# Optimization experiments

Measured on AMD Instinct MI355X. Metric: run time of the kernel, lower is better.

## Reference

```python
"""Two layers of a hybrid diffusion / flow-matching trunk with parallel head groups.

Each layer: adaLN-modulated sandwich RMSNorm around (1) a token-mixing sub-layer whose
mixing width is split into four head groups fed by ONE combined input projection
(A: multi-head latent attention, B: windowed GQA with sink logits, C: bidirectional
gated DeltaNet, D: centred Hyena order-2 long convolution), outputs concatenated into ONE
output projection; (2) a squared-ReLU MLP. Context tokens form an un-noised prefix: they
are modulated by c_ctx and read only context tokens; latent tokens read context + latent.

Inputs: x_prompt (BATCH, SEQ, D_MODEL); x_sample (DEC_BATCH, DEC_SEQ, D_MODEL);
cache_mla_ckv (DEC_BATCH, DEPTH, PAST_LEN, MLA_KV_RANK); cache_mla_kpe (DEC_BATCH, DEPTH, PAST_LEN, MLA_ROPE);
cache_swa_k, cache_swa_v (DEC_BATCH, DEPTH, PAST_LEN, SWA_KV_HEADS, SWA_HD);
state_gdn (DEC_BATCH, DEPTH, 2, GDN_HEADS, GDN_DK, GDN_DV) final context scan states (fwd, bwd);
c (DEC_BATCH, D_MODEL); c_ctx (D_MODEL,); weights stacked over DEPTH.

Returns (y_prompt (BATCH, SEQ, D_MODEL), y_sample (DEC_BATCH, DEC_SEQ, D_MODEL),
 new_mla_ckv (BATCH, DEPTH, SEQ, MLA_KV_RANK), new_mla_kpe (BATCH, DEPTH, SEQ, MLA_ROPE),
 new_swa_k (BATCH, DEPTH, SEQ, SWA_KV_HEADS, SWA_HD), new_swa_v (same),
 new_gdn_state (BATCH, DEPTH, 2, GDN_HEADS, GDN_DK, GDN_DV)).
"""
import math
import jax, jax.numpy as jnp
from jax import lax
import numpy as np

D_MODEL = 1024
BATCH = 16
SEQ = 256
DEPTH = 2
DEC_BATCH = 4
DEC_SEQ = 2048
PAST_LEN = 512

GRID_W = 64
GROUP_W = D_MODEL // 4
HEAD_DIM = 64
MLA_HEADS = GROUP_W // HEAD_DIM
MLA_NOPE = 64
MLA_ROPE = 32
MLA_VDIM = HEAD_DIM
MLA_KV_RANK = 128
MLA_QK = MLA_NOPE + MLA_ROPE
SWA_HEADS = GROUP_W // HEAD_DIM
SWA_KV_HEADS = 2
SWA_HD = HEAD_DIM
SWA_WINDOW = 128
SWA_BLOCK = 128
GDN_HEADS = GROUP_W // HEAD_DIM
GDN_DK = HEAD_DIM
GDN_DV = HEAD_DIM
GDN_CONV = 3
GDN_CHUNK = 64
HY_WIDTH = GROUP_W
HY_ORDER = 2
HY_CONV = 3
HY_BANDS = 8
HY_EMB = 1 + 2 * HY_BANDS
HY_FF = 64
D_FF = 4 * D_MODEL
Q_BLOCK = 128
ROPE_BASE = 10000.0
EPS = 1e-6
F32 = jnp.float32
IN_SIZES = (MLA_HEADS * MLA_QK, MLA_KV_RANK, MLA_ROPE,
            SWA_HEADS * SWA_HD, SWA_KV_HEADS * SWA_HD, SWA_KV_HEADS * SWA_HD,
            GDN_HEADS * (2 * GDN_DK + GDN_DV), GDN_HEADS * GDN_DV, 2 * GDN_HEADS, 2 * GDN_HEADS,
            (HY_ORDER + 1) * HY_WIDTH)
IN_COLS = sum(IN_SIZES)
SPLIT_POINTS = tuple(int(s) for s in np.cumsum(IN_SIZES)[:-1])


def rms_norm(x, g):
    xf = x.astype(F32)
    y = xf * lax.rsqrt(jnp.mean(xf * xf, axis=-1, keepdims=True) + EPS)
    return (y * g.astype(F32)).astype(x.dtype)


def l2norm(x):
    xf = x.astype(F32)
    return xf * lax.rsqrt(jnp.sum(xf * xf, axis=-1, keepdims=True) + EPS)


def axial_rope_angles(row, col, dim):
    n_freq = dim // 4
    inv = ROPE_BASE ** (-jnp.arange(n_freq, dtype=F32) / n_freq)
    ang = jnp.concatenate([row.astype(F32)[:, None] * inv, col.astype(F32)[:, None] * inv], axis=-1)
    return jnp.cos(ang), jnp.sin(ang)


def apply_rope(x, cs):
    cos, sin = cs
    xf = x.astype(F32)
    x1, x2 = xf[..., 0::2], xf[..., 1::2]
    c = cos[None, :, None, :]
    s = sin[None, :, None, :]
    return jnp.stack([x1 * c - x2 * s, x1 * s + x2 * c], axis=-1).reshape(x.shape).astype(x.dtype)


def softmax_with_sink(s, sink):
    m = jnp.maximum(jnp.max(s, axis=-1, keepdims=True), sink)
    p = jnp.exp(s - m)
    return p / (jnp.sum(p, axis=-1, keepdims=True) + jnp.exp(sink - m))


def dense_attention(q, k, v, scale, sink):
    B, Lq, H, dq = q.shape
    Hkv = k.shape[2]
    G = H // Hkv
    nb = Lq // Q_BLOCK
    qb = jnp.moveaxis(q.reshape(B, nb, Q_BLOCK, Hkv, G, dq), 1, 0)

    def one_block(qi):
        s = jnp.einsum('bqhgd,bshd->bhgqs', qi, k, preferred_element_type=F32) * scale
        if sink is None:
            p = jax.nn.softmax(s, axis=-1)
        else:
            p = softmax_with_sink(s, sink.astype(F32).reshape(1, Hkv, G, 1, 1))
        return jnp.einsum('bhgqs,bshd->bqhgd', p.astype(v.dtype), v)

    o = lax.map(one_block, qb)
    return jnp.moveaxis(o, 0, 1).reshape(B, Lq, H, v.shape[-1])


def banded_attention(q, k, v, k_ctx, v_ctx, sink):
    B, L, H, d = q.shape
    Hkv = k.shape[2]
    G = H // Hkv
    W = SWA_BLOCK
    nb = L // W
    pad = ((0, 0), (W, W), (0, 0), (0, 0))
    kp = jnp.pad(k, pad)
    vp = jnp.pad(v, pad)
    idx = jnp.arange(nb)[:, None] * W + jnp.arange(3 * W)[None, :]
    kb = kp[:, idx]
    vb = vp[:, idx]
    qb = q.reshape(B, nb, W, Hkv, G, d)
    scale = d ** -0.5
    s_loc = jnp.einsum('bnqhgd,bnshd->bnhgqs', qb, kb, preferred_element_type=F32) * scale
    qpos = jnp.arange(L).reshape(nb, W)
    kpos = idx - W
    valid = (kpos[:, None, :] >= 0) & (kpos[:, None, :] < L) & (jnp.abs(qpos[:, :, None] - kpos[:, None, :]) <= SWA_WINDOW)
    s_loc = jnp.where(valid[None, :, None, None], s_loc, -jnp.inf)
    s_ctx = jnp.einsum('bnqhgd,bshd->bnhgqs', qb, k_ctx, preferred_element_type=F32) * scale
    s = jnp.concatenate([s_loc, s_ctx], axis=-1)
    p = softmax_with_sink(s, sink.astype(F32).reshape(1, 1, Hkv, G, 1, 1)).astype(v.dtype)
    o = (jnp.einsum('bnhgqs,bnshd->bnqhgd', p[..., :3 * W], vb)
         + jnp.einsum('bnhgqs,bshd->bnqhgd', p[..., 3 * W:], v_ctx))
    return o.reshape(B, L, H, d)


def short_conv(x, w):
    K, C = w.shape
    return lax.conv_general_dilated(x, w.astype(x.dtype)[:, None, :], window_strides=(1,),
                                    padding=[(K // 2, K // 2)],
                                    dimension_numbers=('NWC', 'WIO', 'NWC'),
                                    feature_group_count=C)


def gated_delta_chunked(q, k, v, g_log, beta, s0):
    B, L, H, dk = k.shape
    dv = v.shape[-1]
    C = GDN_CHUNK
    n = L // C
    f = lambda t: t.astype(F32).reshape(B, n, C, H, -1).transpose(1, 0, 3, 2, 4)
    q_, k_, v_ = f(q), f(k), f(v)
    g_ = g_log.astype(F32).reshape(B, n, C, H).transpose(1, 0, 3, 2)
    b_ = beta.astype(F32).reshape(B, n, C, H).transpose(1, 0, 3, 2)
    decay = jnp.cumsum(g_, axis=-1)
    tri = jnp.tril(jnp.ones((C, C), dtype=bool))
    tri_strict = jnp.tril(jnp.ones((C, C), dtype=bool), -1)
    diff = decay[..., :, None] - decay[..., None, :]
    gam = jnp.where(tri, jnp.exp(jnp.where(tri, diff, 0.0)), 0.0)
    kb = k_ * b_[..., None]
    a = jnp.where(tri_strict, jnp.einsum('nbhcd,nbhsd->nbhcs', kb, k_) * gam, 0.0)
    rhs = jnp.concatenate([v_ * b_[..., None], kb * jnp.exp(decay)[..., None]], axis=-1)
    sol = lax.linalg.triangular_solve(a + jnp.eye(C, dtype=F32), rhs, left_side=True, lower=True,
                                      unit_diagonal=True)
    u_v, w = sol[..., :dv], sol[..., dv:]
    attn_qk = jnp.einsum('nbhcd,nbhsd->nbhcs', q_, k_) * gam
    q_dec = q_ * jnp.exp(decay)[..., None]
    k_tail = k_ * jnp.exp(decay[..., -1:] - decay)[..., None]
    tail = jnp.exp(decay[..., -1])

    def step(S, xs):
        uv_c, w_c, aqk_c, qd_c, kt_c, tl_c = xs
        u = uv_c - jnp.einsum('bhck,bhkv->bhcv', w_c, S)
        o = jnp.einsum('bhck,bhkv->bhcv', qd_c, S) + jnp.einsum('bhcs,bhsv->bhcv', aqk_c, u)
        S = S * tl_c[..., None, None] + jnp.einsum('bhck,bhcv->bhkv', kt_c, u)
        return S, o

    s_final, o = lax.scan(step, s0.astype(F32), (u_v, w, attn_qk, q_dec, k_tail, tail))
    return o.transpose(1, 0, 3, 2, 4).reshape(B, L, H, dv), s_final


def gdn_mixer(gqkv, gz, ga, gb, P, s0_f, s0_b):
    B, L, _ = gqkv.shape
    qkv = jax.nn.silu(short_conv(gqkv, P['gdn_conv']))
    q, k, v = jnp.split(qkv, 3, axis=-1)
    q = l2norm(q.reshape(B, L, GDN_HEADS, GDN_DK)) * (GDN_DK ** -0.5)
    k = l2norm(k.reshape(B, L, GDN_HEADS, GDN_DK))
    v = v.reshape(B, L, GDN_HEADS, GDN_DV)
    a = ga.reshape(B, L, 2, GDN_HEADS).astype(F32)
    b = gb.reshape(B, L, 2, GDN_HEADS).astype(F32)
    g_log = -jnp.exp(P['gdn_a_log'].astype(F32)) * jax.nn.softplus(a + P['gdn_dt_bias'].astype(F32))
    beta = jax.nn.sigmoid(b)
    o_f, s_f = gated_delta_chunked(q, k, v, g_log[:, :, 0], beta[:, :, 0], s0_f)
    flip = lambda t: jnp.flip(t, axis=1)
    o_b, s_b = gated_delta_chunked(flip(q), flip(k), flip(v), flip(g_log[:, :, 1]), flip(beta[:, :, 1]), s0_b)
    o = o_f + flip(o_b)
    o = rms_norm(o, P['gdn_norm']) * jax.nn.silu(gz.reshape(B, L, GDN_HEADS, GDN_DV).astype(F32))
    return o.reshape(B, L, GDN_HEADS * GDN_DV), s_f, s_b


def hyena_filters(L, P):
    t = jnp.arange(L, dtype=F32)
    t01 = t / max(L - 1, 1)
    w = 2.0 * math.pi * t / L
    bands = jnp.linspace(1e-4, HY_BANDS - 1, HY_BANDS, dtype=F32)
    feats = jnp.concatenate([t01[:, None], jnp.cos(w[:, None] * bands), -jnp.sin(w[:, None] * bands)], axis=-1)
    freq = P['hy_freq'].astype(F32)
    h = jnp.sin(freq[0] * (feats @ P['hy_w1'].astype(F32) + P['hy_b1'].astype(F32)))
    h = jnp.sin(freq[1] * (h @ P['hy_w2'].astype(F32) + P['hy_b2'].astype(F32)))
    h = h @ P['hy_w3'].astype(F32)
    dist = jnp.abs(t - (L // 2)) / (L / 2)
    h = h * jnp.exp(-dist[:, None] * jnp.abs(P['hy_decay'].astype(F32)))
    return jnp.transpose(h.reshape(L, HY_ORDER, HY_WIDTH), (1, 0, 2))


def long_conv_centred(u, h, bias):
    L = u.shape[1]
    uf = jnp.fft.rfft(u.astype(F32), n=2 * L, axis=1)
    hf = jnp.fft.rfft(h, n=2 * L, axis=0)
    y = jnp.fft.irfft(uf * hf[None], n=2 * L, axis=1)[:, L // 2: L // 2 + L]
    return y + u.astype(F32) * bias.astype(F32)


def hyena_mixer(hu, P):
    L = hu.shape[1]
    u = short_conv(hu, P['hy_conv'])
    v, x1, x2 = jnp.split(u.astype(F32), 3, axis=-1)
    filt = hyena_filters(L, P)
    z = x1 * long_conv_centred(v, filt[0], P['hy_bias'][0])
    return x2 * long_conv_centred(z, filt[1], P['hy_bias'][1])


def project(h, w_in):
    return jnp.split(jnp.einsum('bld,de->ble', h, w_in), SPLIT_POINTS, axis=-1)


def mla_expand(ckv, kpe, w_ukv):
    B, L, _ = ckv.shape
    kv = jnp.einsum('blr,re->ble', ckv, w_ukv).reshape(B, L, MLA_HEADS, MLA_NOPE + MLA_VDIM)
    k = jnp.concatenate([kv[..., :MLA_NOPE], jnp.broadcast_to(kpe[:, :, None, :], (B, L, MLA_HEADS, MLA_ROPE))], axis=-1)
    return k, kv[..., MLA_NOPE:]


def merge_heads(o_a, o_b, o_c, o_d, w_out, dtype):
    B, L = o_a.shape[:2]
    o = jnp.concatenate([t.reshape(B, L, -1).astype(dtype) for t in (o_a, o_b, o_c, o_d)], axis=-1)
    return jnp.einsum('ble,ed->bld', o, w_out)


def mixer_context(h, P):
    B, L, _ = h.shape
    mq, ckv, kpe, sq, sk, sv, gqkv, gz, ga, gb, hu = project(h, P['w_in'])
    ckv = rms_norm(ckv, P['mla_kv_norm'])
    k_a, v_a = mla_expand(ckv, kpe, P['mla_w_ukv'])
    o_a = dense_attention(mq.reshape(B, L, MLA_HEADS, MLA_QK), k_a, v_a, MLA_QK ** -0.5, None)
    k_b = sk.reshape(B, L, SWA_KV_HEADS, SWA_HD)
    v_b = sv.reshape(B, L, SWA_KV_HEADS, SWA_HD)
    o_b = dense_attention(sq.reshape(B, L, SWA_HEADS, SWA_HD), k_b, v_b, SWA_HD ** -0.5, P['swa_sink'])
    zero = jnp.zeros((B, GDN_HEADS, GDN_DK, GDN_DV), F32)
    o_c, s_f, s_b = gdn_mixer(gqkv, gz, ga, gb, P, zero, zero)
    o_d = hyena_mixer(hu, P)
    out = merge_heads(o_a, o_b, o_c, o_d, P['w_out'], h.dtype)
    return out, (ckv, kpe, k_b, v_b, jnp.stack([s_f, s_b], axis=1))


def mixer_latent(h, P, rope_a, rope_b, ctx):
    B, L, _ = h.shape
    ckv_c, kpe_c, k_c, v_c, st = ctx
    mq, ckv, kpe, sq, sk, sv, gqkv, gz, ga, gb, hu = project(h, P['w_in'])
    ckv = rms_norm(ckv, P['mla_kv_norm'])
    kpe = apply_rope(kpe[:, :, None, :], rope_a)[:, :, 0, :]
    q_a = mq.reshape(B, L, MLA_HEADS, MLA_QK)
    q_a = jnp.concatenate([q_a[..., :MLA_NOPE], apply_rope(q_a[..., MLA_NOPE:], rope_a)], axis=-1)
    k_lat, v_lat = mla_expand(ckv, kpe, P['mla_w_ukv'])
    k_ctx, v_ctx = mla_expand(ckv_c, kpe_c, P['mla_w_ukv'])
    o_a = dense_attention(q_a, jnp.concatenate([k_lat, k_ctx], axis=1),
                          jnp.concatenate([v_lat, v_ctx], axis=1), MLA_QK ** -0.5, None)
    q_b = apply_rope(sq.reshape(B, L, SWA_HEADS, SWA_HD), rope_b)
    k_b = apply_rope(sk.reshape(B, L, SWA_KV_HEADS, SWA_HD), rope_b)
    v_b = sv.reshape(B, L, SWA_KV_HEADS, SWA_HD)
    o_b = banded_attention(q_b, k_b, v_b, k_c, v_c, P['swa_sink'])
    o_c, _, _ = gdn_mixer(gqkv, gz, ga, gb, P, st[:, 0], st[:, 1])
    o_d = hyena_mixer(hu, P)
    return merge_heads(o_a, o_b, o_c, o_d, P['w_out'], h.dtype), None


def trunk_layer(x, cond, P, mixer):
    mod = jnp.einsum('bd,de->be', jax.nn.silu(cond), P['w_ada']) + P['b_ada']
    sh1, sc1, gt1, sh2, sc2, gt2 = jnp.split(mod[:, None, :], 6, axis=-1)
    h = rms_norm(x, P['g_pre_mix']) * (1.0 + sc1) + sh1
    o, extra = mixer(h)
    x = x + gt1 * rms_norm(o, P['g_post_mix'])
    h = rms_norm(x, P['g_pre_mlp']) * (1.0 + sc2) + sh2
    m = jnp.einsum('blf,fd->bld', jnp.square(jax.nn.relu(jnp.einsum('bld,df->blf', h, P['mlp_w1']))), P['mlp_w2'])
    x = x + gt2 * rms_norm(m, P['g_post_mlp'])
    return x, extra


def setup_inputs(seed: int = 0) -> dict:
    key = jax.random.key(seed)
    ks = jax.random.split(key, 36)
    D = D_MODEL

    def nrm(i, shape, scale):
        return jax.random.normal(ks[i], shape, F32) * scale

    def unif(i, shape, lo, hi):
        return jax.random.uniform(ks[i], shape, F32, lo, hi)

    dt = jnp.exp(unif(22, (DEPTH, 2, GDN_HEADS), math.log(1e-3), math.log(1e-1)))
    return {
        'x_prompt': nrm(0, (BATCH, SEQ, D), 1.0),
        'x_sample': nrm(1, (DEC_BATCH, DEC_SEQ, D), 1.0),
        'cache_mla_ckv': nrm(2, (DEC_BATCH, DEPTH, PAST_LEN, MLA_KV_RANK), 1.0),
        'cache_mla_kpe': nrm(3, (DEC_BATCH, DEPTH, PAST_LEN, MLA_ROPE), 1.0),
        'cache_swa_k': nrm(4, (DEC_BATCH, DEPTH, PAST_LEN, SWA_KV_HEADS, SWA_HD), 1.0),
        'cache_swa_v': nrm(5, (DEC_BATCH, DEPTH, PAST_LEN, SWA_KV_HEADS, SWA_HD), 1.0),
        'state_gdn': nrm(6, (DEC_BATCH, DEPTH, 2, GDN_HEADS, GDN_DK, GDN_DV), 0.1),
        'c': nrm(7, (DEC_BATCH, D), 1.0),
        'c_ctx': nrm(8, (D,), 1.0),
        'w_ada': nrm(9, (DEPTH, D, 6 * D), 0.5 * D ** -0.5),
        'b_ada': nrm(10, (DEPTH, 6 * D), 0.02),
        'g_pre_mix': 1.0 + nrm(11, (DEPTH, D), 0.05),
        'g_post_mix': 1.0 + nrm(12, (DEPTH, D), 0.05),
        'g_pre_mlp': 1.0 + nrm(13, (DEPTH, D), 0.05),
        'g_post_mlp': 1.0 + nrm(14, (DEPTH, D), 0.05),
        'w_in': nrm(15, (DEPTH, D, IN_COLS), D ** -0.5),
        'w_out': nrm(16, (DEPTH, D, D), D ** -0.5),
        'mla_kv_norm': 1.0 + nrm(17, (DEPTH, MLA_KV_RANK), 0.05),
        'mla_w_ukv': nrm(18, (DEPTH, MLA_KV_RANK, MLA_HEADS * (MLA_NOPE + MLA_VDIM)), MLA_KV_RANK ** -0.5),
        'swa_sink': nrm(19, (DEPTH, SWA_HEADS), 0.5),
        'gdn_conv': nrm(20, (DEPTH, GDN_CONV, GDN_HEADS * (2 * GDN_DK + GDN_DV)), GDN_CONV ** -0.5),
        'gdn_a_log': jnp.log(unif(21, (DEPTH, 2, GDN_HEADS), 1.0, 16.0)),
        'gdn_dt_bias': dt + jnp.log(-jnp.expm1(-dt)),
        'gdn_norm': 1.0 + nrm(23, (DEPTH, GDN_DV), 0.05),
        'hy_conv': nrm(24, (DEPTH, HY_CONV, (HY_ORDER + 1) * HY_WIDTH), HY_CONV ** -0.5),
        'hy_w1': nrm(25, (DEPTH, HY_EMB, HY_FF), HY_EMB ** -0.5),
        'hy_b1': nrm(26, (DEPTH, HY_FF), 0.1),
        'hy_w2': nrm(27, (DEPTH, HY_FF, HY_FF), HY_FF ** -0.5),
        'hy_b2': nrm(28, (DEPTH, HY_FF), 0.1),
        'hy_w3': nrm(29, (DEPTH, HY_FF, HY_ORDER * HY_WIDTH), 0.05 * HY_FF ** -0.5),
        'hy_freq': 1.0 + nrm(30, (DEPTH, 2, HY_FF), 0.1),
        'hy_decay': unif(31, (DEPTH, HY_ORDER * HY_WIDTH), 3.0, 15.0),
        'hy_bias': nrm(32, (DEPTH, HY_ORDER, HY_WIDTH), 0.1),
        'mlp_w1': nrm(33, (DEPTH, D, D_FF), D ** -0.5),
        'mlp_w2': nrm(34, (DEPTH, D_FF, D), D_FF ** -0.5),
    }


def reference(x_prompt, x_sample, cache_mla_ckv, cache_mla_kpe, cache_swa_k, cache_swa_v, state_gdn,
              c, c_ctx, w_ada, b_ada, g_pre_mix, g_post_mix, g_pre_mlp, g_post_mlp, w_in, w_out,
              mla_kv_norm, mla_w_ukv, swa_sink, gdn_conv, gdn_a_log, gdn_dt_bias, gdn_norm,
              hy_conv, hy_w1, hy_b1, hy_w2, hy_b2, hy_w3, hy_freq, hy_decay, hy_bias, mlp_w1, mlp_w2):
    cond_ctx = jnp.broadcast_to(c_ctx[None, :], (x_prompt.shape[0], c_ctx.shape[0]))
    n_lat = x_sample.shape[1]
    rows = n_lat // GRID_W
    row = jnp.repeat(jnp.arange(rows), GRID_W)
    col = jnp.tile(jnp.arange(GRID_W), rows)
    rope_a = axial_rope_angles(row, col, MLA_ROPE)
    rope_b = axial_rope_angles(row, col, SWA_HD)
    xp = x_prompt
    xs = x_sample
    ckv_l, kpe_l, k_l, v_l, st_l = [], [], [], [], []
    for l in range(DEPTH):
        P = dict(w_ada=w_ada[l], b_ada=b_ada[l], g_pre_mix=g_pre_mix[l], g_post_mix=g_post_mix[l],
                 g_pre_mlp=g_pre_mlp[l], g_post_mlp=g_post_mlp[l], w_in=w_in[l], w_out=w_out[l],
                 mla_kv_norm=mla_kv_norm[l], mla_w_ukv=mla_w_ukv[l], swa_sink=swa_sink[l],
                 gdn_conv=gdn_conv[l], gdn_a_log=gdn_a_log[l], gdn_dt_bias=gdn_dt_bias[l],
                 gdn_norm=gdn_norm[l], hy_conv=hy_conv[l], hy_w1=hy_w1[l], hy_b1=hy_b1[l],
                 hy_w2=hy_w2[l], hy_b2=hy_b2[l], hy_w3=hy_w3[l], hy_freq=hy_freq[l],
                 hy_decay=hy_decay[l], hy_bias=hy_bias[l], mlp_w1=mlp_w1[l], mlp_w2=mlp_w2[l])
        xp, new = trunk_layer(xp, cond_ctx, P, lambda h: mixer_context(h, P))
        ckv_l.append(new[0])
        kpe_l.append(new[1])
        k_l.append(new[2])
        v_l.append(new[3])
        st_l.append(new[4])
        ctx = (cache_mla_ckv[:, l], cache_mla_kpe[:, l], cache_swa_k[:, l], cache_swa_v[:, l], state_gdn[:, l])
        xs, _ = trunk_layer(xs, c, P, lambda h: mixer_latent(h, P, rope_a, rope_b, ctx))
    new_mla_ckv = jnp.stack(ckv_l, axis=1)
    new_mla_kpe = jnp.stack(kpe_l, axis=1)
    new_swa_k = jnp.stack(k_l, axis=1)
    new_swa_v = jnp.stack(v_l, axis=1)
    new_gdn_state = jnp.stack(st_l, axis=1)
    return (xp, xs, new_mla_ckv, new_mla_kpe, new_swa_k, new_swa_v, new_gdn_state)
```

## Files before the change

kernel.hip:

```cpp
#include <hip/hip_runtime.h>
#include <hip/hip_cooperative_groups.h>
#include <cstdio>
#include <cstdint>
namespace cg = cooperative_groups;

typedef unsigned short bf16_t;
typedef short bf16x8 __attribute__((ext_vector_type(8)));
typedef float f32x4 __attribute__((ext_vector_type(4)));

#define NT 512
#define EPSV 1e-6f

constexpr int D = 1024, TC = 4096, TL = 8192, T = TC + TL, INC = 2864, INCP = 3072, DFF = 4096;
enum { I_XP = 0, I_XS, I_CCKV, I_CKPE, I_CSK, I_CSV, I_STATE, I_C, I_CCTX, I_WADA, I_BADA, I_GPREMIX, I_GPOSTMIX, I_GPREMLP, I_GPOSTMLP,
       I_WIN, I_WOUT, I_KVNORM, I_WUKV, I_SINK, I_GCONV, I_GALOG, I_GDT, I_GNORM, I_HCONV, I_HW1, I_HB1, I_HW2, I_HB2, I_HW3, I_HFREQ,
       I_HDECAY, I_HBIAS, I_W1, I_W2, N_IN };
constexpr int C_MQ = 0, C_CKV = 384, C_KPE = 512, C_SQ = 544, C_SK = 800, C_SV = 928, C_GQKV = 1056, C_GZ = 1824, C_GA = 2080, C_GB = 2088, C_HU = 2096;
constexpr size_t O_YP = 0, O_YS = (size_t)TC * D, O_CKV = (size_t)T * D, O_KPE = O_CKV + 16 * 2 * 256 * 128, O_SK = O_KPE + 16 * 2 * 256 * 32,
                 O_SV = O_SK + 16 * 2 * 256 * 128, O_ST = O_SV + 16 * 2 * 256 * 128;

constexpr size_t al(size_t x) { return (x + 255) & ~(size_t)255; }
constexpr size_t W_WIN = 0;
constexpr size_t W_WOUT = W_WIN + al((size_t)2 * INCP * D * 2);
constexpr size_t W_W1 = W_WOUT + al((size_t)2 * D * D * 2);
constexpr size_t W_W2 = W_W1 + al((size_t)2 * DFF * D * 2);
constexpr size_t W_WUKV = W_W2 + al((size_t)2 * DFF * D * 2);
constexpr size_t W_CKVC = W_WUKV + al((size_t)2 * 512 * 128 * 2);
constexpr size_t W_KVC = W_CKVC + al((size_t)2 * 2048 * 128 * 2);
constexpr size_t W_KPEC = W_KVC + al((size_t)2 * 2048 * 512 * 2);
constexpr size_t W_KSWC = W_KPEC + al((size_t)2 * 2048 * 32 * 2);
constexpr size_t W_VSWC = W_KSWC + al((size_t)2 * 2048 * 128 * 2);
constexpr size_t W_MODP = W_VSWC + al((size_t)2 * 2048 * 128 * 2);
constexpr size_t W_MOD = W_MODP + al((size_t)16 * 2 * 5 * 6144 * 4);
constexpr size_t W_FILT = W_MOD + al((size_t)2 * 5 * 6144 * 4);
constexpr size_t W_ROPEA = W_FILT + al((size_t)2 * 2304 * 512 * 4);
constexpr size_t W_ROPEB = W_ROPEA + al((size_t)2048 * 16 * 2 * 4);
constexpr size_t W_BAR = W_ROPEB + al((size_t)2048 * 32 * 2 * 4);
constexpr size_t W_H = W_BAR + al(16384);
constexpr size_t W_BIG = W_H + al((size_t)T * D * 2);
constexpr size_t W_PROJ = W_BIG;
constexpr size_t W_CKVN = W_PROJ + al((size_t)T * INC * 2);
constexpr size_t W_KPE = W_CKVN + al((size_t)T * 128 * 2);
constexpr size_t W_QMLA = W_KPE + al((size_t)T * 32 * 2);
constexpr size_t W_QSWA = W_QMLA + al((size_t)T * 384 * 2);
constexpr size_t W_KSWA = W_QSWA + al((size_t)T * 256 * 2);
constexpr size_t W_VSWA = W_KSWA + al((size_t)T * 128 * 2);
constexpr size_t W_GQ = W_VSWA + al((size_t)T * 128 * 2);
constexpr size_t W_GK = W_GQ + al((size_t)T * 256 * 2);
constexpr size_t W_GV = W_GK + al((size_t)T * 256 * 2);
constexpr size_t W_GZ = W_GV + al((size_t)T * 256 * 2);
constexpr size_t W_GG = W_GZ + al((size_t)T * 256 * 2);
constexpr size_t W_GBETA = W_GG + al((size_t)T * 8 * 4);
constexpr size_t W_HV = W_GBETA + al((size_t)T * 8 * 4);
constexpr size_t W_HX1 = W_HV + al((size_t)T * 256 * 2);
constexpr size_t W_HX2 = W_HX1 + al((size_t)T * 256 * 2);
constexpr size_t W_GAQK = W_HX2 + al((size_t)T * 256 * 2);
constexpr size_t W_GKTT = W_GAQK + al((size_t)1536 * 4096 * 2);
constexpr size_t W_GEDEC = W_GKTT + al((size_t)1536 * 4096 * 2);
constexpr size_t W_GTAIL = W_GEDEC + al((size_t)1536 * 64 * 4);
constexpr size_t W_MIX_END = W_GTAIL + al((size_t)1536 * 4);
constexpr size_t W_KVX = W_PROJ;
constexpr size_t W_OF = W_KVX + al((size_t)T * 512 * 2);
constexpr size_t W_OB = W_OF + al((size_t)T * 256 * 2);
constexpr size_t W_YT = W_OB + al((size_t)T * 256 * 2);
constexpr size_t W_GUV = W_YT + al((size_t)T * 256 * 2);
constexpr size_t W_GW = W_GUV + al((size_t)1536 * 4096 * 2);
constexpr size_t W_OVL_END = W_GW + al((size_t)1536 * 4096 * 2);
static_assert(W_OVL_END <= W_CKVN, "overlay overflow");
constexpr size_t W_OP = W_PROJ;
static_assert(W_OP + (size_t)T * D * 4 <= W_CKVN, "OP overflow");
constexpr size_t W_HID = W_BIG;
constexpr size_t W_M = W_HID + al((size_t)T * DFF * 2);
constexpr size_t W_END = (W_M + (size_t)T * D * 4) > W_MIX_END ? (W_M + (size_t)T * D * 4) : W_MIX_END;
static_assert(W_END <= (size_t)256 * 1024 * 1024, "workspace overflow");

struct KP {
    const float* in[N_IN];
    float* out;
    unsigned char* ws;
    int ph_lo, ph_hi;
    int tid, pad;
};

__device__ __forceinline__ float bf2f(bf16_t v) { return __uint_as_float(((unsigned)v) << 16); }
__device__ __forceinline__ bf16_t f2bf(float f) {
    unsigned u = __float_as_uint(f);
    u += 0x7fffu + ((u >> 16) & 1u);
    return (bf16_t)(u >> 16);
}
__device__ __forceinline__ float wave_sum(float v) {
#pragma unroll
    for (int o = 32; o > 0; o >>= 1) v += __shfl_xor(v, o);
    return v;
}
__device__ __forceinline__ float siluf(float x) { return x / (1.f + __expf(-x)); }
__device__ __forceinline__ void unpack8(uint4 w, float* o) {
    o[0] = __uint_as_float(w.x << 16); o[1] = __uint_as_float(w.x & 0xffff0000u);
    o[2] = __uint_as_float(w.y << 16); o[3] = __uint_as_float(w.y & 0xffff0000u);
    o[4] = __uint_as_float(w.z << 16); o[5] = __uint_as_float(w.z & 0xffff0000u);
    o[6] = __uint_as_float(w.w << 16); o[7] = __uint_as_float(w.w & 0xffff0000u);
}
__device__ __forceinline__ int cond_row(int tok) { return tok < TC ? 0 : 1 + ((tok - TC) >> 11); }

template <class TT> __device__ __forceinline__ TT* wsp(const KP& p, size_t off) { return (TT*)(p.ws + off); }

__device__ __forceinline__ void tr_unit(const float* __restrict__ src, bf16_t* __restrict__ dst, int K, int N, int Npad, int kt, int nt, float* lds, int tid_) {
    const int tid = tid_;
#pragma unroll
    for (int i = 0; i < 2; i++) {
        const int c = tid + i * 512, k = c >> 4, n4 = (c & 15) * 4, n = nt * 64 + n4;
        f32x4 v = (f32x4){0.f, 0.f, 0.f, 0.f};
        if (n < N) v = *(const f32x4*)(src + (size_t)(kt * 64 + k) * N + n);
        lds[k * 65 + n4] = v[0]; lds[k * 65 + n4 + 1] = v[1]; lds[k * 65 + n4 + 2] = v[2]; lds[k * 65 + n4 + 3] = v[3];
    }
    __syncthreads();
    {
        const int n = tid >> 3, k8 = (tid & 7) * 8, gn = nt * 64 + n;
        float f[8];
#pragma unroll
        for (int e = 0; e < 8; e++) f[e] = lds[(k8 + e) * 65 + n];
        uint4 w;
        w.x = (unsigned)f2bf(f[0]) | ((unsigned)f2bf(f[1]) << 16); w.y = (unsigned)f2bf(f[2]) | ((unsigned)f2bf(f[3]) << 16);
        w.z = (unsigned)f2bf(f[4]) | ((unsigned)f2bf(f[5]) << 16); w.w = (unsigned)f2bf(f[6]) | ((unsigned)f2bf(f[7]) << 16);
        if (gn < Npad) *(uint4*)(dst + (size_t)gn * K + kt * 64 + k8) = w;
    }
    __syncthreads();
}

__device__ __forceinline__ void ada_unit(const KP& p, int u, float* lds) {
    const int l = u / 192, rem = u % 192, chunk = rem / 12, eb = rem % 12, tid = p.tid, e = eb * 512 + tid;
    if (tid < 320) {
        int r = tid >> 6, d = tid & 63;
        float x = (r == 0) ? p.in[I_CCTX][chunk * 64 + d] : p.in[I_C][(r - 1) * 1024 + chunk * 64 + d];
        lds[r * 64 + d] = x / (1.f + __expf(-x));
    }
    __syncthreads();
    float a0 = 0, a1 = 0, a2 = 0, a3 = 0, a4 = 0;
    const float* w = p.in[I_WADA] + ((size_t)l * 1024 + chunk * 64) * 6144 + e;
#pragma unroll 8
    for (int d = 0; d < 64; d++) {
        float wv = w[(size_t)d * 6144];
        a0 += lds[d] * wv; a1 += lds[64 + d] * wv; a2 += lds[128 + d] * wv; a3 += lds[192 + d] * wv; a4 += lds[256 + d] * wv;
    }
    float* mp = wsp<float>(p, W_MODP) + ((size_t)(chunk * 2 + l) * 5) * 6144 + e;
    mp[0] = a0; mp[6144] = a1; mp[2 * 6144] = a2; mp[3 * 6144] = a3; mp[4 * 6144] = a4;
    __syncthreads();
}

__device__ __forceinline__ void filt_unit(const KP& p, int u, float* lds) {
    const int l = u / 288, tg = u % 288, wid = p.tid >> 6, lane = p.tid & 63;
    const int tglob = tg * 8 + wid;
    int L, j;
    if (tglob < 256) { L = 256; j = tglob; } else { L = 2048; j = tglob - 256; }
    float* h1 = lds + wid * 128;
    float* h2 = h1 + 64;
    const float tj = (float)j;
    const float t01 = tj / (float)(L - 1);
    const float w = 6.283185307179586f * tj / (float)L;
    const float* w1 = p.in[I_HW1] + (size_t)l * 17 * 64;
    float s = t01 * w1[lane];
#pragma unroll
    for (int b = 0; b < 8; b++) {
        float band = 1e-4f + (float)b * ((7.0f - 1e-4f) / 7.0f);
        float a = w * band;
        s += __cosf(a) * w1[(1 + b) * 64 + lane];
        s += -__sinf(a) * w1[(9 + b) * 64 + lane];
    }
    s += p.in[I_HB1][l * 64 + lane];
    h1[lane] = __sinf(p.in[I_HFREQ][(l * 2 + 0) * 64 + lane] * s);
    __syncthreads();
    const float* w2 = p.in[I_HW2] + (size_t)l * 64 * 64;
    float s2 = 0;
#pragma unroll 8
    for (int i = 0; i < 64; i++) s2 += h1[i] * w2[i * 64 + lane];
    s2 += p.in[I_HB2][l * 64 + lane];
    h2[lane] = __sinf(p.in[I_HFREQ][(l * 2 + 1) * 64 + lane] * s2);
    __syncthreads();
    const float* w3 = p.in[I_HW3] + (size_t)l * 64 * 512;
    const float dist = fabsf(tj - (float)(L / 2)) / (float)(L / 2);
    float* stage = lds + 1024 + wid * 512;
#pragma unroll
    for (int m = 0; m < 8; m++) {
        int col = lane + 64 * m;
        float a = 0;
#pragma unroll 8
        for (int i = 0; i < 64; i++) a += h2[i] * w3[i * 512 + col];
        stage[col] = a * __expf(-dist * fabsf(p.in[I_HDECAY][l * 512 + col]));
    }
    __syncthreads();
    {
        const int col = p.tid;
        const int j0 = (tg < 32) ? tg * 8 : tg * 8 - 256;
        const int Lt = (tg < 32) ? 256 : 2048;
        bf16_t* ft = wsp<bf16_t>(p, W_FILT) + (size_t)l * 1179648 + (tg < 32 ? 0 : 131072) + (size_t)col * Lt + j0;
        unsigned w[4];
#pragma unroll
        for (int e = 0; e < 8; e += 2) w[e >> 1] = (unsigned)f2bf(lds[1024 + e * 512 + col]) | ((unsigned)f2bf(lds[1024 + (e + 1) * 512 + col]) << 16);
        *(uint4*)ft = make_uint4(w[0], w[1], w[2], w[3]);
    }
    __syncthreads();
}

__device__ __forceinline__ void cachecvt_unit(const KP& p, int u) {
    const float* src; bf16_t* dst; int Wd; int uu = u;
    if (uu < 128) { src = p.in[I_CCKV]; dst = wsp<bf16_t>(p, W_CKVC); Wd = 128; }
    else if (uu < 160) { uu -= 128; src = p.in[I_CKPE]; dst = wsp<bf16_t>(p, W_KPEC); Wd = 32; }
    else if (uu < 288) { uu -= 160; src = p.in[I_CSK]; dst = wsp<bf16_t>(p, W_KSWC); Wd = 128; }
    else { uu -= 288; src = p.in[I_CSV]; dst = wsp<bf16_t>(p, W_VSWC); Wd = 128; }
#pragma unroll
    for (int i = 0; i < 8; i++) {
        int idx = uu * 4096 + i * 512 + p.tid;
        int per_l = 2048 * Wd;
        int l = idx / per_l, r = idx % per_l, bs = r / Wd, d = r % Wd, b = bs >> 9, s = bs & 511;
        dst[idx] = f2bf(src[((size_t)(b * 2 + l) * 512 + s) * Wd + d]);
    }
}

__device__ __forceinline__ void rope_unit(const KP& p, int u) {
    int idx = u * 512 + p.tid;
    float* ra = wsp<float>(p, W_ROPEA);
    float* rb = wsp<float>(p, W_ROPEB);
    if (idx < 2048 * 16) {
        int t = idx >> 4, pp = idx & 15, row = t >> 6, col = t & 63;
        float inv = __builtin_amdgcn_exp2f(-(float)(pp & 7) * (13.287712379549449f / 8.f));
        float ang = (float)(pp < 8 ? row : col) * inv;
        ra[idx * 2] = __cosf(ang); ra[idx * 2 + 1] = __sinf(ang);
    } else {
        int i2 = idx - 2048 * 16;
        int t = i2 >> 5, pp = i2 & 31, row = t >> 6, col = t & 63;
        float inv = __builtin_amdgcn_exp2f(-(float)(pp & 15) * (13.287712379549449f / 16.f));
        float ang = (float)(pp < 16 ? row : col) * inv;
        rb[i2 * 2] = __cosf(ang); rb[i2 * 2 + 1] = __sinf(ang);
    }
}

enum { EPI_BF16 = 0, EPI_F32 = 1, EPI_RELU2 = 2 };
template <int EPI>
__device__ __forceinline__ void gemm_tile(const bf16_t* __restrict__ A, int lda, const bf16_t* __restrict__ Bt, int ldb, int K, int m0, int n0, int N,
                          void* Cout, int ldc, unsigned char* lds, int tid_) {
    const int tid = tid_, wid = tid >> 6, lane = tid & 63, wr = wid >> 1, wc = wid & 1, fr = lane & 15, fq = lane >> 4;
    unsigned char* As = lds;
    unsigned char* Bs = lds + 256 * 144;
    f32x4 acc[4][4];
#pragma unroll
    for (int m = 0; m < 4; m++)
#pragma unroll
        for (int n = 0; n < 4; n++) acc[m][n] = (f32x4){0.f, 0.f, 0.f, 0.f};
    const int nk = K / 64;
    const int lr = tid >> 3, lkc = tid & 7;
    const bf16_t* ga = A + (size_t)(m0 + lr) * lda + lkc * 8;
    const bf16_t* gb = Bt + (size_t)(n0 + lr) * ldb + lkc * 8;
    uint4 ra0, ra1, ra2, ra3, rb0, rb1;
#define GLOAD(kt_) do { \
    ra0 = *(const uint4*)(ga + (kt_) * 64); ra1 = *(const uint4*)(ga + (size_t)64 * lda + (kt_) * 64); \
    ra2 = *(const uint4*)(ga + (size_t)128 * lda + (kt_) * 64); ra3 = *(const uint4*)(ga + (size_t)192 * lda + (kt_) * 64); \
    rb0 = *(const uint4*)(gb + (kt_) * 64); rb1 = *(const uint4*)(gb + (size_t)64 * ldb + (kt_) * 64); } while (0)
    GLOAD(0);
    for (int kt = 0; kt < nk; kt++) {
        __syncthreads();
        *(uint4*)(As + lr * 144 + lkc * 16) = ra0; *(uint4*)(As + (lr + 64) * 144 + lkc * 16) = ra1;
        *(uint4*)(As + (lr + 128) * 144 + lkc * 16) = ra2; *(uint4*)(As + (lr + 192) * 144 + lkc * 16) = ra3;
        *(uint4*)(Bs + lr * 144 + lkc * 16) = rb0; *(uint4*)(Bs + (lr + 64) * 144 + lkc * 16) = rb1;
        __syncthreads();
        if (kt + 1 < nk) GLOAD(kt + 1);
#pragma unroll
        for (int ks = 0; ks < 2; ks++) {
            bf16x8 a[4], b[4];
#pragma unroll
            for (int m = 0; m < 4; m++) a[m] = *(const bf16x8*)(As + (wr * 64 + m * 16 + fr) * 144 + ks * 64 + fq * 16);
#pragma unroll
            for (int n = 0; n < 4; n++) b[n] = *(const bf16x8*)(Bs + (wc * 64 + n * 16 + fr) * 144 + ks * 64 + fq * 16);
#pragma unroll
            for (int m = 0; m < 4; m++)
#pragma unroll
                for (int n = 0; n < 4; n++) acc[m][n] = __builtin_amdgcn_mfma_f32_16x16x32_bf16(b[n], a[m], acc[m][n], 0, 0, 0);
        }
    }
#pragma unroll
    for (int m = 0; m < 4; m++) {
        const int row = m0 + wr * 64 + m * 16 + fr;
#pragma unroll
        for (int n = 0; n < 4; n++) {
            const int col = n0 + wc * 64 + n * 16 + fq * 4;
            if (col < N) {
                f32x4 v = acc[m][n];
                if (EPI == EPI_F32) {
                    *(f32x4*)((float*)Cout + (size_t)row * ldc + col) = v;
                } else {
                    if (EPI == EPI_RELU2) {
#pragma unroll
                        for (int j = 0; j < 4; j++) { float r = fmaxf(v[j], 0.f); v[j] = r * r; }
                    }
                    uint2 w;
                    w.x = (unsigned)f2bf(v[0]) | ((unsigned)f2bf(v[1]) << 16);
                    w.y = (unsigned)f2bf(v[2]) | ((unsigned)f2bf(v[3]) << 16);
                    *(uint2*)((bf16_t*)Cout + (size_t)row * ldc + col) = w;
                }
            }
        }
    }
    __syncthreads();
}

template <int EPI>
__device__ __forceinline__ void gemm_phase(const bf16_t* A, int lda, const bf16_t* Bt, int ldb, int K, int M, int N, void* C, int ldc, unsigned char* lds, int vb, int nvb, int tid_) {
    const int tm = M / 256, tn = (N + 127) / 128;
    for (int u = vb; u < tm * tn; u += nvb) {
        int pm = u % tm, pn = u / tm;
        gemm_tile<EPI>(A, lda, Bt, ldb, K, pm * 256, pn * 128, N, C, ldc, lds, tid_);
    }
}


namespace pg8 {
#define PG8_LAS __attribute__((address_space(3)))
typedef unsigned u32x4 __attribute__((ext_vector_type(4)));
constexpr int BM = 256, BK = 64, HALF = 128, HTB = HALF * BK * 2, STAGE_BYTES = 8 * HTB, NXCD = 8, WGM = 8;
__device__ __forceinline__ int lds_byte(int r, int c) { const int st = (r >> 4) * 2 + (c >> 5), rr = r & 15, cc = c & 31, ob = rr * 64 + cc * 2; return st * 1024 + (ob ^ (((ob >> 9) & 1) << 5)); }
__device__ __forceinline__ void stage_rc(int b, int& R, int& C) { const int st = b / 1024, sb = b % 1024, swz = sb ^ (((sb >> 9) & 1) << 5); R = (st >> 1) * 16 + swz / 64; C = (st & 1) * 32 + (swz % 64) / 2; }
__device__ __forceinline__ int perm32(int rho) { const int n = rho >> 4, i = rho & 15; return 8 * (i >> 2) + 4 * n + (i & 3); }
struct Unit { int pm, pn; };
struct Gemm { const bf16_t* A; const bf16_t* Bt; int M, N, K; };
struct StaticOrder {
    int nM, nN, nwg, G, c;
    __device__ void init(int M, int N, int G_, int c_) { nM = M / BM; nN = N / BM; nwg = nM * nN; G = G_; c = c_; }
    __device__ bool next(int i, Unit& u) const {
        const long L = (long)i * G + c; if (L >= nwg) return false;
        int wgid = (int)L; { const int q = nwg / NXCD, r = nwg % NXCD, xcd = wgid % NXCD, off = wgid / NXCD; wgid = (xcd < r ? xcd * (q + 1) : r * (q + 1) + (xcd - r) * q) + off; }
        const int nig = WGM * nN, gid = wgid / nig, fm = gid * WGM, gsz = (nM - fm) < WGM ? (nM - fm) : WGM;
        u.pm = fm + ((wgid % nig) % gsz); u.pn = (wgid % nig) / gsz; return true;
    }
};
__device__ __forceinline__ unsigned cvt_pk_bf16(float lo, float hi) { unsigned r; asm volatile("v_cvt_pk_bf16_f32 %0, %1, %2" : "=v"(r) : "v"(lo), "v"(hi)); return r; }
struct EpiF32 {
    static constexpr bool PERM = false;
    float* C; int ldc;
    __device__ __forceinline__ void operator()(const f32x4 (&acc)[2][2][4][2], const Unit& u, int wr, int wc, int fr, int fq) const {
        const int row0 = u.pm * BM + wr * 64 + fr, col0 = u.pn * BM + wc * 32 + 4 * fq;
#pragma unroll
        for (int ai = 0; ai < 2; ++ai)
#pragma unroll
            for (int m = 0; m < 4; ++m) { float* rowp = C + (size_t)(row0 + ai * HALF + m * 16) * ldc + col0;
#pragma unroll
                for (int bj = 0; bj < 2; ++bj)
#pragma unroll
                    for (int n = 0; n < 2; ++n) *(f32x4*)(rowp + bj * HALF + n * 16) = acc[ai][bj][m][n]; }
    }
};
template <int ACT  > struct EpiBf16 {
    static constexpr bool PERM = true;
    bf16_t* O; int ldc; int ncols;
    __device__ __forceinline__ void operator()(const f32x4 (&acc)[2][2][4][2], const Unit& u, int wr, int wc, int fr, int fq) const {
        const int row0 = u.pm * BM + wr * 64 + fr, col0 = u.pn * BM + wc * 32 + 8 * fq;
#pragma unroll
        for (int ai = 0; ai < 2; ++ai)
#pragma unroll
            for (int m = 0; m < 4; ++m) { bf16_t* rowp = O + (size_t)(row0 + ai * HALF + m * 16) * ldc + col0;
#pragma unroll
                for (int bj = 0; bj < 2; ++bj) { f32x4 v0 = acc[ai][bj][m][0], v1 = acc[ai][bj][m][1];
                    if (ACT == 1) {
#pragma unroll
                        for (int j = 0; j < 4; ++j) { const float a = fmaxf(v0[j], 0.f), b = fmaxf(v1[j], 0.f); v0[j] = a * a; v1[j] = b * b; } }
                    u32x4 w; w.x = cvt_pk_bf16(v0[0], v0[1]); w.y = cvt_pk_bf16(v0[2], v0[3]); w.z = cvt_pk_bf16(v1[0], v1[1]); w.w = cvt_pk_bf16(v1[2], v1[3]);
                    if (col0 + bj * HALF < ncols) *(u32x4*)(rowp + bj * HALF) = w; } }
    }
};

template <class Epi>
__device__ __forceinline__ void gemm_phase(PG8_LAS unsigned char* lds, const Gemm g, const StaticOrder& S, const Epi& E, const int tid) {
    const int wid = __builtin_amdgcn_readfirstlane(tid >> 6), lane = tid & 63, wr = wid >> 2, wc = wid & 3, fr = lane & 15, fq = lane >> 4;
    const int K = g.K, nt = K / BK;
    unsigned voffA[2], voffB[2];
#pragma unroll
    for (int i = 0; i < 2; ++i) { int R, C; stage_rc(tid * 16 + i * 8192, R, C); const int Rb = Epi::PERM ? ((R & ~31) + perm32(R & 31)) : R;
        voffA[i] = (unsigned)(R * K + C) * 2u; voffB[i] = (unsigned)(Rb * K + C) * 2u; }
    const size_t kstep = (size_t)(BK * 2);
    const size_t hstep = (size_t)HALF * K * 2;
    const size_t tstep = 2 * hstep;
    const unsigned ldsw = (unsigned)wid * 1024u;
    const int aoff = lds_byte(wr * 64 + fr, fq * 8), boff = lds_byte(wc * 32 + fr, fq * 8);
#define PG8_SA(b, h) (((b) * 2 + (h)) * HTB)
#define PG8_SB(b, h) ((4 + (b) * 2 + (h)) * HTB)
#define PG8_STAGE(bufoff, gbase, voff) do { _Pragma("unroll") for (int _i = 0; _i < 2; ++_i) \
        __builtin_amdgcn_global_load_lds((const unsigned*)((const char*)(gbase) + (voff)[_i]), (PG8_LAS unsigned*)(lds + (bufoff) + ldsw + _i * 8192), 16, 0, 0); } while (0)
#define PG8_LDA(dst, b, h) do { _Pragma("unroll") for (int m = 0; m < 4; ++m) _Pragma("unroll") for (int k = 0; k < 2; ++k) dst[m][k] = *(const PG8_LAS bf16x8*)(lds + PG8_SA(b, h) + aoff + m * 2048 + k * 1024); } while (0)
#define PG8_LDB(dst, b, h) do { _Pragma("unroll") for (int n = 0; n < 2; ++n) _Pragma("unroll") for (int k = 0; k < 2; ++k) dst[n][k] = *(const PG8_LAS bf16x8*)(lds + PG8_SB(b, h) + boff + n * 2048 + k * 1024); } while (0)
#define PG8_MMA(ai, bj, At, Bt) do { __builtin_amdgcn_s_setprio(1); _Pragma("unroll") for (int m = 0; m < 4; ++m) _Pragma("unroll") for (int n = 0; n < 2; ++n) _Pragma("unroll") for (int k = 0; k < 2; ++k) \
        acc[ai][bj][m][n] = __builtin_amdgcn_mfma_f32_16x16x32_bf16(Bt[n][k], At[m][k], acc[ai][bj][m][n], 0, 0, 0); __builtin_amdgcn_s_setprio(0); } while (0)
#define PG8_WAIT_V(n) asm volatile("s_waitcnt vmcnt(" #n ")" ::: "memory")
#define PG8_WAIT_L(n) asm volatile("s_waitcnt lgkmcnt(" #n ")" ::: "memory")
#define PG8_BAR __builtin_amdgcn_s_barrier()
#define PG8_SCHED __builtin_amdgcn_sched_barrier(0)
    Unit cur, nxt; int ui = 0;
    if (!S.next(0, cur)) return;
    f32x4 acc[2][2][4][2];
#pragma unroll
    for (int a = 0; a < 2; ++a)
#pragma unroll
        for (int b = 0; b < 2; ++b)
#pragma unroll
            for (int m = 0; m < 4; ++m)
#pragma unroll
                for (int n = 0; n < 2; ++n) acc[a][b][m][n] = (f32x4){0.f, 0.f, 0.f, 0.f};
    bf16x8 At[4][2], B0[2][2], B1[2][2];
    const char* cA = (const char*)g.A + (size_t)cur.pm * tstep; const char* cB = (const char*)g.Bt + (size_t)cur.pn * tstep;
    PG8_STAGE(PG8_SB(0, 0), cB, voffB); PG8_STAGE(PG8_SA(0, 0), cA, voffA); PG8_STAGE(PG8_SB(0, 1), cB + hstep, voffB); PG8_STAGE(PG8_SA(0, 1), cA + hstep, voffA);
    if (wr == 1) PG8_BAR;
    PG8_WAIT_V(4); PG8_BAR;
    PG8_STAGE(PG8_SB(1, 0), cB + kstep, voffB); PG8_STAGE(PG8_SA(1, 0), cA + kstep, voffA); PG8_STAGE(PG8_SB(1, 1), cB + hstep + kstep, voffB);
    PG8_WAIT_V(6); PG8_BAR;
    for (;;) {
        const bool has_next = S.next(ui + 1, nxt);
        const char* nA = has_next ? (const char*)g.A + (size_t)nxt.pm * tstep : cA; const char* nB = has_next ? (const char*)g.Bt + (size_t)nxt.pn * tstep : cB;
        for (int t = 0; t < nt; t += 2) {
            const bool last = (t == nt - 2);
            const char* a1 = cA + (size_t)(t + 1) * kstep;
            const char* a2 = last ? nA : cA + (size_t)(t + 2) * kstep; const char* b2 = last ? nB : cB + (size_t)(t + 2) * kstep;
            const char* a3 = a2 + kstep; const char* b3 = b2 + kstep;
            PG8_LDB(B0, 0, 0); PG8_SCHED; PG8_LDA(At, 0, 0); PG8_STAGE(PG8_SA(1, 1), a1 + hstep, voffA);
            PG8_WAIT_L(8); PG8_BAR; PG8_WAIT_L(0); PG8_MMA(0, 0, At, B0); PG8_BAR; PG8_SCHED;
            PG8_LDB(B1, 0, 1); PG8_STAGE(PG8_SB(0, 0), b2, voffB);
            PG8_BAR; PG8_WAIT_L(0); PG8_MMA(0, 1, At, B1); PG8_BAR;
            PG8_LDA(At, 0, 1); PG8_STAGE(PG8_SA(0, 0), a2, voffA);
            PG8_BAR; PG8_WAIT_L(0); PG8_MMA(1, 0, At, B0); PG8_BAR; PG8_SCHED;
            PG8_STAGE(PG8_SB(0, 1), b2 + hstep, voffB);
            PG8_WAIT_V(6); PG8_BAR; PG8_MMA(1, 1, At, B1); PG8_BAR;
            PG8_LDB(B0, 1, 0); PG8_SCHED; PG8_LDA(At, 1, 0); PG8_STAGE(PG8_SA(0, 1), a2 + hstep, voffA);
            PG8_WAIT_L(8); PG8_BAR; PG8_WAIT_L(0); PG8_MMA(0, 0, At, B0); PG8_BAR; PG8_SCHED;
            PG8_LDB(B1, 1, 1); PG8_STAGE(PG8_SB(1, 0), b3, voffB);
            PG8_BAR; PG8_WAIT_L(0); PG8_MMA(0, 1, At, B1); PG8_BAR;
            PG8_LDA(At, 1, 1); PG8_STAGE(PG8_SA(1, 0), a3, voffA);
            PG8_BAR; PG8_WAIT_L(0); PG8_MMA(1, 0, At, B0); PG8_BAR; PG8_SCHED;
            PG8_STAGE(PG8_SB(1, 1), b3 + hstep, voffB);
            PG8_WAIT_V(6); PG8_BAR; PG8_MMA(1, 1, At, B1); PG8_BAR;
        }
        E(acc, cur, wr, wc, fr, fq);
        if (!has_next) break;
#pragma unroll
        for (int a = 0; a < 2; ++a)
#pragma unroll
            for (int b = 0; b < 2; ++b)
#pragma unroll
                for (int m = 0; m < 4; ++m)
#pragma unroll
                    for (int n = 0; n < 2; ++n) acc[a][b][m][n] = (f32x4){0.f, 0.f, 0.f, 0.f};
        cur = nxt; cA = nA; cB = nB; ++ui;
    }
    PG8_WAIT_V(0);
    if (wr == 0) PG8_BAR;
    PG8_BAR;
#undef PG8_SA
#undef PG8_SB
#undef PG8_STAGE
#undef PG8_LDA
#undef PG8_LDB
#undef PG8_MMA
#undef PG8_WAIT_V
#undef PG8_WAIT_L
#undef PG8_BAR
#undef PG8_SCHED
}
}

template <class Epi>
__device__ __forceinline__ void gemm8_phase(const bf16_t* A, const bf16_t* Bt, int M, int N, int K, const Epi& E, unsigned char* lds, int vb, int nvb, int tid) {
    pg8::Gemm g{A, Bt, M, N, K};
    pg8::StaticOrder S; S.init(M, N, nvb, vb);
    __syncthreads();
    pg8::gemm_phase<Epi>((PG8_LAS unsigned char*)lds, g, S, E, tid);
    __syncthreads();
}

__device__ __forceinline__ void resnorm_phase(const KP& p, const float* xprompt, const float* xsample, const bf16_t* y, const float* g_post, int gate_off, int ly,
                              const float* g_pre, int sc_off, int sh_off, int lh, int vb, int nvb) {
    const int wid = p.tid >> 6, lane = p.tid & 63;
    float* X = p.out;
    bf16_t* H = wsp<bf16_t>(p, W_H);
    const float* MOD = wsp<float>(p, W_MOD);
    for (int u = vb; u < T / 32; u += nvb) {
        const int tok0 = u * 32 + wid * 4;
        const int cr = cond_row(tok0);
        f32x4 xv[4][4];
        uint4 yw[4][2];
#pragma unroll
        for (int r = 0; r < 4; r++) {
            const int tok = tok0 + r;
            const float* xs = xprompt ? (tok < TC ? xprompt + (size_t)tok * D : xsample + (size_t)(tok - TC) * D) : X + (size_t)tok * D;
#pragma unroll
            for (int i = 0; i < 2; i++) {
                xv[r][2 * i] = *(const f32x4*)(xs + i * 512 + lane * 8);
                xv[r][2 * i + 1] = *(const f32x4*)(xs + i * 512 + lane * 8 + 4);
                if (y) yw[r][i] = *(const uint4*)(y + (size_t)tok * D + i * 512 + lane * 8);
            }
        }
        if (y) {
            const float* gate = MOD + (size_t)(ly * 5 + cr) * 6144 + gate_off;
            f32x4 gg[4];
#pragma unroll
            for (int i = 0; i < 2; i++)
#pragma unroll
                for (int hh = 0; hh < 2; hh++) {
                    const f32x4 gp = *(const f32x4*)(g_post + i * 512 + lane * 8 + hh * 4);
                    const f32x4 gt = *(const f32x4*)(gate + i * 512 + lane * 8 + hh * 4);
                    gg[2 * i + hh] = gp * gt;
                }
#pragma unroll
            for (int r = 0; r < 4; r++) {
                float yf[16];
                unpack8(yw[r][0], yf); unpack8(yw[r][1], yf + 8);
                float ss = 0.f;
#pragma unroll
                for (int e = 0; e < 16; e++) ss += yf[e] * yf[e];
                ss = wave_sum(ss);
                const float rs = rsqrtf(ss * (1.f / 1024.f) + EPSV);
#pragma unroll
                for (int q4 = 0; q4 < 4; q4++)
#pragma unroll
                    for (int j = 0; j < 4; j++) xv[r][q4][j] += gg[q4][j] * (yf[q4 * 4 + j] * rs);
            }
        }
        if (y || xprompt) {
#pragma unroll
            for (int r = 0; r < 4; r++)
#pragma unroll
                for (int i = 0; i < 2; i++) {
                    *(f32x4*)(X + (size_t)(tok0 + r) * D + i * 512 + lane * 8) = xv[r][2 * i];
                    *(f32x4*)(X + (size_t)(tok0 + r) * D + i * 512 + lane * 8 + 4) = xv[r][2 * i + 1];
                }
        }
        if (g_pre) {
            const float* sc = MOD + (size_t)(lh * 5 + cr) * 6144 + sc_off;
            const float* sh = MOD + (size_t)(lh * 5 + cr) * 6144 + sh_off;
            f32x4 mm[4], aa[4];
#pragma unroll
            for (int q4 = 0; q4 < 4; q4++) {
                const int co = (q4 >> 1) * 512 + lane * 8 + (q4 & 1) * 4;
                const f32x4 gp = *(const f32x4*)(g_pre + co);
                const f32x4 s1 = *(const f32x4*)(sc + co);
                aa[q4] = *(const f32x4*)(sh + co);
                mm[q4] = gp * (s1 + 1.f);
            }
#pragma unroll
            for (int r = 0; r < 4; r++) {
                float ss = 0.f;
#pragma unroll
                for (int q4 = 0; q4 < 4; q4++) ss += xv[r][q4][0] * xv[r][q4][0] + xv[r][q4][1] * xv[r][q4][1] + xv[r][q4][2] * xv[r][q4][2] + xv[r][q4][3] * xv[r][q4][3];
                ss = wave_sum(ss);
                const float rs = rsqrtf(ss * (1.f / 1024.f) + EPSV);
#pragma unroll
                for (int i = 0; i < 2; i++) {
                    float hv[8];
#pragma unroll
                    for (int j = 0; j < 4; j++) { hv[j] = xv[r][2 * i][j] * rs * mm[2 * i][j] + aa[2 * i][j]; hv[4 + j] = xv[r][2 * i + 1][j] * rs * mm[2 * i + 1][j] + aa[2 * i + 1][j]; }
                    uint4 w;
                    w.x = pg8::cvt_pk_bf16(hv[0], hv[1]); w.y = pg8::cvt_pk_bf16(hv[2], hv[3]); w.z = pg8::cvt_pk_bf16(hv[4], hv[5]); w.w = pg8::cvt_pk_bf16(hv[6], hv[7]);
                    *(uint4*)(H + (size_t)(tok0 + r) * D + i * 512 + lane * 8) = w;
                }
            }
        }
    }
}

__device__ __forceinline__ void tok_decode(int tok, bool& lat, int& b, int& t, int& L) {
    lat = tok >= TC;
    if (!lat) { b = tok >> 8; t = tok & 255; L = 256; } else { const int q = tok - TC; b = q >> 11; t = q & 2047; L = 2048; }
}
__device__ __forceinline__ uint4 pack8(const float* f) {
    uint4 w;
    w.x = pg8::cvt_pk_bf16(f[0], f[1]); w.y = pg8::cvt_pk_bf16(f[2], f[3]); w.z = pg8::cvt_pk_bf16(f[4], f[5]); w.w = pg8::cvt_pk_bf16(f[6], f[7]);
    return w;
}
template <int U, class LD, class CP>
__device__ __forceinline__ void run_task(int nbi, int vb, int nvb, int tid, LD load, CP comp) {
    for (int u0 = vb; u0 < nbi; u0 += nvb * U) {
        if constexpr (U == 1) { auto d0 = load(u0 * NT + tid); comp(u0 * NT + tid, d0); }
        if constexpr (U == 2) {
            const int i0 = u0 * NT + tid, i1 = ((u0 + nvb < nbi) ? u0 + nvb : u0) * NT + tid;
            auto d0 = load(i0); auto d1 = load(i1);
            comp(i0, d0); comp(i1, d1);
        }
        if constexpr (U == 4) {
            const int i0 = u0 * NT + tid, i1 = ((u0 + nvb < nbi) ? u0 + nvb : u0) * NT + tid, i2 = ((u0 + 2 * nvb < nbi) ? u0 + 2 * nvb : u0) * NT + tid,
                      i3 = ((u0 + 3 * nvb < nbi) ? u0 + 3 * nvb : u0) * NT + tid;
            auto d0 = load(i0); auto d1 = load(i1); auto d2 = load(i2); auto d3 = load(i3);
            comp(i0, d0); comp(i1, d1); comp(i2, d2); comp(i3, d3);
        }
    }
}
struct Ld1 { uint4 a; };
struct Ld2 { uint4 a, b; };
struct Ld3 { uint4 a, b, c; };
__device__ __forceinline__ void prep_phase(const KP& p, int l, int vb, int nvb) {
    const int tid = p.tid;
    const bf16_t* PROJ = wsp<bf16_t>(p, W_PROJ);
    const float* RA = wsp<float>(p, W_ROPEA); const float* RB = wsp<float>(p, W_ROPEB);
    {
        const float* cw = p.in[I_GCONV] + (size_t)l * 3 * 768;
        bf16_t* GQ = wsp<bf16_t>(p, W_GQ);
        static_assert(W_GK == W_GQ + (size_t)T * 256 * 2 && W_GV == W_GK + (size_t)T * 256 * 2, "GQ/GK/GV must be contiguous");
        run_task<2>(T * 96 / NT, vb, nvb, tid,
            [&](int idx) __attribute__((always_inline)) { const int tok = idx / 96, grp = idx - tok * 96; bool lat; int b, t, L; tok_decode(tok, lat, b, t, L);
                const bf16_t* s = PROJ + (size_t)tok * INC + C_GQKV + grp * 8; Ld3 d;
                d.b = *(const uint4*)s;
                d.a = (t > 0) ? *(const uint4*)(s - INC) : make_uint4(0u, 0u, 0u, 0u);
                d.c = (t < L - 1) ? *(const uint4*)(s + INC) : make_uint4(0u, 0u, 0u, 0u);
                return d; },
            [&](int idx, const Ld3& d) __attribute__((always_inline)) { const int tok = idx / 96, grp = idx - tok * 96;
                float xp[8], xc[8], xn[8], y[8]; unpack8(d.a, xp); unpack8(d.b, xc); unpack8(d.c, xn);
                float ss = 0.f;
#pragma unroll
                for (int e = 0; e < 8; e++) {
                    const int ch = grp * 8 + e;
                    float v = xp[e] * cw[ch] + xc[e] * cw[768 + ch] + xn[e] * cw[1536 + ch];
                    v = v / (1.f + __expf(-v));
                    y[e] = v; ss += v * v;
                }
                ss += __shfl_xor(ss, 1); ss += __shfl_xor(ss, 2); ss += __shfl_xor(ss, 4);
                if (grp < 64) { const float sc = rsqrtf(ss + EPSV) * (grp < 32 ? 0.125f : 1.f);
#pragma unroll
                    for (int e = 0; e < 8; e++) y[e] *= sc; }
                bf16_t* dst = GQ + (size_t)(grp >> 5) * ((size_t)T * 256) + (size_t)tok * 256 + (grp & 31) * 8;
                *(uint4*)dst = pack8(y); });
    }
    {
        bf16_t* CKVN = wsp<bf16_t>(p, W_CKVN);
        run_task<4>(T * 16 / NT, vb, nvb, tid,
            [&](int idx) __attribute__((always_inline)) { const int tok = idx >> 4, grp = idx & 15; Ld1 d; d.a = *(const uint4*)(PROJ + (size_t)tok * INC + C_CKV + grp * 8); return d; },
            [&](int idx, const Ld1& d) __attribute__((always_inline)) { const int tok = idx >> 4, grp = idx & 15; bool lat; int b, t, L; tok_decode(tok, lat, b, t, L);
                float x[8]; unpack8(d.a, x);
                float ss = 0.f;
#pragma unroll
                for (int e = 0; e < 8; e++) ss += x[e] * x[e];
                ss += __shfl_xor(ss, 1); ss += __shfl_xor(ss, 2); ss += __shfl_xor(ss, 4); ss += __shfl_xor(ss, 8);
                const float rs = rsqrtf(ss * (1.f / 128.f) + EPSV);
                const float* gw = p.in[I_KVNORM] + l * 128 + grp * 8;
#pragma unroll
                for (int e = 0; e < 8; e++) x[e] = x[e] * rs * gw[e];
                *(uint4*)(CKVN + (size_t)tok * 128 + grp * 8) = pack8(x);
                if (!lat) { float* o = p.out + O_CKV + ((size_t)(b * 2 + l) * 256 + t) * 128 + grp * 8;
                    *(f32x4*)o = (f32x4){x[0], x[1], x[2], x[3]}; *(f32x4*)(o + 4) = (f32x4){x[4], x[5], x[6], x[7]}; } });
    }
    {
        run_task<4>(T * 148 / NT, vb, nvb, tid,
            [&](int idx) __attribute__((always_inline)) { const int tok = idx / 148, sg = idx - tok * 148; int col;
                if (sg < 4) col = C_KPE + sg * 8; else if (sg < 52) col = C_MQ + (sg - 4) * 8; else if (sg < 84) col = C_SQ + (sg - 52) * 8;
                else if (sg < 100) col = C_SK + (sg - 84) * 8; else if (sg < 116) col = C_SV + (sg - 100) * 8; else col = C_GZ + (sg - 116) * 8;
                Ld1 d; d.a = *(const uint4*)(PROJ + (size_t)tok * INC + col); return d; },
            [&](int idx, const Ld1& d) __attribute__((always_inline)) { const int tok = idx / 148, sg = idx - tok * 148; bool lat; int b, t, L; tok_decode(tok, lat, b, t, L);
                bf16_t* dst; const float* rope = nullptr; float* cout = nullptr; const size_t ob = (size_t)(b * 2 + l) * 256 + t;
                if (sg < 4) { dst = wsp<bf16_t>(p, W_KPE) + (size_t)tok * 32 + sg * 8; rope = RA + (t * 16 + sg * 4) * 2; cout = p.out + O_KPE + ob * 32 + sg * 8; }
                else if (sg < 52) { const int g2 = sg - 4, part = g2 % 12; dst = wsp<bf16_t>(p, W_QMLA) + (size_t)tok * 384 + g2 * 8; if (part >= 8) rope = RA + (t * 16 + (part - 8) * 4) * 2; }
                else if (sg < 84) { const int g2 = sg - 52; dst = wsp<bf16_t>(p, W_QSWA) + (size_t)tok * 256 + g2 * 8; rope = RB + (t * 32 + (g2 & 7) * 4) * 2; }
                else if (sg < 100) { const int g2 = sg - 84; dst = wsp<bf16_t>(p, W_KSWA) + (size_t)tok * 128 + g2 * 8; rope = RB + (t * 32 + (g2 & 7) * 4) * 2; cout = p.out + O_SK + ob * 128 + g2 * 8; }
                else if (sg < 116) { const int g2 = sg - 100; dst = wsp<bf16_t>(p, W_VSWA) + (size_t)tok * 128 + g2 * 8; cout = p.out + O_SV + ob * 128 + g2 * 8; }
                else { const int g2 = sg - 116; dst = wsp<bf16_t>(p, W_GZ) + (size_t)tok * 256 + g2 * 8; }
                uint4 w = d.a;
                if (lat) {
                    if (rope) {
                        float x[8]; unpack8(d.a, x);
                        const f32x4 c0 = *(const f32x4*)rope, c1 = *(const f32x4*)(rope + 4);
                        float y[8];
                        y[0] = x[0] * c0[0] - x[1] * c0[1]; y[1] = x[0] * c0[1] + x[1] * c0[0];
                        y[2] = x[2] * c0[2] - x[3] * c0[3]; y[3] = x[2] * c0[3] + x[3] * c0[2];
                        y[4] = x[4] * c1[0] - x[5] * c1[1]; y[5] = x[4] * c1[1] + x[5] * c1[0];
                        y[6] = x[6] * c1[2] - x[7] * c1[3]; y[7] = x[6] * c1[3] + x[7] * c1[2];
                        w = pack8(y);
                    }
                } else if (cout) {
                    float x[8]; unpack8(d.a, x);
                    *(f32x4*)cout = (f32x4){x[0], x[1], x[2], x[3]}; *(f32x4*)(cout + 4) = (f32x4){x[4], x[5], x[6], x[7]};
                }
                *(uint4*)dst = w; });
    }
    {
        float* GG = wsp<float>(p, W_GG); float* GBETA = wsp<float>(p, W_GBETA);
        run_task<2>(T / NT, vb, nvb, tid,
            [&](int idx) __attribute__((always_inline)) { Ld2 d; d.a = *(const uint4*)(PROJ + (size_t)idx * INC + C_GA); d.b = *(const uint4*)(PROJ + (size_t)idx * INC + C_GB); return d; },
            [&](int idx, const Ld2& d) __attribute__((always_inline)) { float a[8], bb[8], go[8], bo[8]; unpack8(d.a, a); unpack8(d.b, bb);
#pragma unroll
                for (int e = 0; e < 8; e++) {
                    const float xx = a[e] + p.in[I_GDT][l * 8 + e];
                    const float sp = xx > 20.f ? xx : __logf(1.f + __expf(xx));
                    go[e] = -__expf(p.in[I_GALOG][l * 8 + e]) * sp;
                    bo[e] = 1.f / (1.f + __expf(-bb[e]));
                }
                *(f32x4*)(GG + (size_t)idx * 8) = (f32x4){go[0], go[1], go[2], go[3]}; *(f32x4*)(GG + (size_t)idx * 8 + 4) = (f32x4){go[4], go[5], go[6], go[7]};
                *(f32x4*)(GBETA + (size_t)idx * 8) = (f32x4){bo[0], bo[1], bo[2], bo[3]}; *(f32x4*)(GBETA + (size_t)idx * 8 + 4) = (f32x4){bo[4], bo[5], bo[6], bo[7]}; });
    }
}

template <int D2, bool MASK>
__device__ __forceinline__ void attn_seg(const float* q, float* acc, float& m, float& lsum, const bf16_t* k1, int s1, const bf16_t* k2, int s2,
                                         const bf16_t* v, int sv, int j0, int j1, int tq) {
#pragma unroll 1
    for (int j = j0; j < j1; j += 2) {
        float sa = 0.f, sb = 0.f;
        const bf16_t* kpa = k1 + (size_t)j * s1;
        const bf16_t* kpb = kpa + s1;
#pragma unroll
        for (int c = 0; c < 8; c++) {
            float ka[8], kb[8]; unpack8(*(const uint4*)(kpa + c * 8), ka); unpack8(*(const uint4*)(kpb + c * 8), kb);
#pragma unroll
            for (int e = 0; e < 8; e++) { sa += q[c * 8 + e] * ka[e]; sb += q[c * 8 + e] * kb[e]; }
        }
        if (D2 > 0) {
            const bf16_t* k2a = k2 + (size_t)j * s2;
            const bf16_t* k2b = k2a + s2;
#pragma unroll
            for (int c = 0; c < D2 / 8; c++) {
                float ka[8], kb[8]; unpack8(*(const uint4*)(k2a + c * 8), ka); unpack8(*(const uint4*)(k2b + c * 8), kb);
#pragma unroll
                for (int e = 0; e < 8; e++) { sa += q[64 + c * 8 + e] * ka[e]; sb += q[64 + c * 8 + e] * kb[e]; }
            }
        }
        if (MASK) {
            int dlt = tq - j; if (dlt > 128 || dlt < -128) sa = -1e30f;
            dlt -= 1; if (dlt > 128 || dlt < -128) sb = -1e30f;
        }
        const float mn = fmaxf(m, fmaxf(sa, sb));
        const float alpha = __expf(m - mn);
        const float pa = __expf(sa - mn), pb = __expf(sb - mn);
        lsum = lsum * alpha + pa + pb;
        m = mn;
        const bf16_t* va = v + (size_t)j * sv;
        const bf16_t* vb = va + sv;
#pragma unroll
        for (int c = 0; c < 8; c++) {
            float xa[8], xb[8]; unpack8(*(const uint4*)(va + c * 8), xa); unpack8(*(const uint4*)(vb + c * 8), xb);
#pragma unroll
            for (int e = 0; e < 8; e++) acc[c * 8 + e] = acc[c * 8 + e] * alpha + pa * xa[e] + pb * xb[e];
        }
    }
}

__device__ __forceinline__ void mla_wave(const KP& p, int l, bool lat, int b, int h, int qblk, int lane) {
    const int L = lat ? 2048 : 256, seq0 = lat ? TC + b * 2048 : b * 256;
    const int tq = seq0 + qblk * 64 + lane;
    const bf16_t* QMLA = wsp<bf16_t>(p, W_QMLA);
    const bf16_t* KVX = wsp<bf16_t>(p, W_KVX);
    const bf16_t* KPE = wsp<bf16_t>(p, W_KPE);
    float q[96], acc[64];
    const float scale = 0.10206207261596577f;
#pragma unroll
    for (int c = 0; c < 12; c++) {
        float t8[8]; unpack8(*(const uint4*)(QMLA + (size_t)tq * 384 + h * 96 + c * 8), t8);
#pragma unroll
        for (int e = 0; e < 8; e++) q[c * 8 + e] = t8[e] * scale;
    }
#pragma unroll
    for (int d = 0; d < 64; d++) acc[d] = 0.f;
    float m = -1e30f, lsum = 0.f;
    attn_seg<32, false>(q, acc, m, lsum, KVX + (size_t)seq0 * 512 + h * 128, 512, KPE + (size_t)seq0 * 32, 32, KVX + (size_t)seq0 * 512 + h * 128 + 64, 512, 0, L, 0);
    if (lat) {
        const bf16_t* KVC = wsp<bf16_t>(p, W_KVC) + ((size_t)l * 2048 + b * 512) * 512;
        const bf16_t* KPEC = wsp<bf16_t>(p, W_KPEC) + ((size_t)l * 2048 + b * 512) * 32;
        attn_seg<32, false>(q, acc, m, lsum, KVC + h * 128, 512, KPEC, 32, KVC + h * 128 + 64, 512, 0, 512, 0);
    }
    const float inv = 1.f / lsum;
    bf16_t* O = wsp<bf16_t>(p, W_H) + (size_t)tq * 1024 + h * 64;
#pragma unroll
    for (int c = 0; c < 8; c++) {
        uint4 w;
        w.x = (unsigned)f2bf(acc[c * 8 + 0] * inv) | ((unsigned)f2bf(acc[c * 8 + 1] * inv) << 16);
        w.y = (unsigned)f2bf(acc[c * 8 + 2] * inv) | ((unsigned)f2bf(acc[c * 8 + 3] * inv) << 16);
        w.z = (unsigned)f2bf(acc[c * 8 + 4] * inv) | ((unsigned)f2bf(acc[c * 8 + 5] * inv) << 16);
        w.w = (unsigned)f2bf(acc[c * 8 + 6] * inv) | ((unsigned)f2bf(acc[c * 8 + 7] * inv) << 16);
        *(uint4*)(O + c * 8) = w;
    }
}

__device__ __forceinline__ void swa_wave(const KP& p, int l, bool lat, int b, int h, int qblk, int lane) {
    const int L = lat ? 2048 : 256, seq0 = lat ? TC + b * 2048 : b * 256;
    const int tql = qblk * 64 + lane, tq = seq0 + tql, hk = h >> 1;
    const bf16_t* QSWA = wsp<bf16_t>(p, W_QSWA);
    const bf16_t* KSWA = wsp<bf16_t>(p, W_KSWA);
    const bf16_t* VSWA = wsp<bf16_t>(p, W_VSWA);
    float q[64], acc[64];
#pragma unroll
    for (int c = 0; c < 8; c++) {
        float t8[8]; unpack8(*(const uint4*)(QSWA + (size_t)tq * 256 + h * 64 + c * 8), t8);
#pragma unroll
        for (int e = 0; e < 8; e++) q[c * 8 + e] = t8[e] * 0.125f;
    }
#pragma unroll
    for (int d = 0; d < 64; d++) acc[d] = 0.f;
    float m = p.in[I_SINK][l * 4 + h], lsum = 1.f;
    if (lat) {
        int jlo = qblk * 64 - 128; if (jlo < 0) jlo = 0;
        int jhi = qblk * 64 + 64 + 128; if (jhi > L) jhi = L;
        attn_seg<0, true>(q, acc, m, lsum, KSWA + (size_t)seq0 * 128 + hk * 64, 128, nullptr, 0, VSWA + (size_t)seq0 * 128 + hk * 64, 128, jlo, jhi, tql);
        const bf16_t* KC = wsp<bf16_t>(p, W_KSWC) + ((size_t)l * 2048 + b * 512) * 128 + hk * 64;
        const bf16_t* VC = wsp<bf16_t>(p, W_VSWC) + ((size_t)l * 2048 + b * 512) * 128 + hk * 64;
        attn_seg<0, false>(q, acc, m, lsum, KC, 128, nullptr, 0, VC, 128, 0, 512, 0);
    } else {
        attn_seg<0, false>(q, acc, m, lsum, KSWA + (size_t)seq0 * 128 + hk * 64, 128, nullptr, 0, VSWA + (size_t)seq0 * 128 + hk * 64, 128, 0, L, 0);
    }
    const float inv = 1.f / lsum;
    bf16_t* O = wsp<bf16_t>(p, W_H) + (size_t)tq * 1024 + 256 + h * 64;
#pragma unroll
    for (int c = 0; c < 8; c++) {
        uint4 w;
        w.x = (unsigned)f2bf(acc[c * 8 + 0] * inv) | ((unsigned)f2bf(acc[c * 8 + 1] * inv) << 16);
        w.y = (unsigned)f2bf(acc[c * 8 + 2] * inv) | ((unsigned)f2bf(acc[c * 8 + 3] * inv) << 16);
        w.z = (unsigned)f2bf(acc[c * 8 + 4] * inv) | ((unsigned)f2bf(acc[c * 8 + 5] * inv) << 16);
        w.w = (unsigned)f2bf(acc[c * 8 + 6] * inv) | ((unsigned)f2bf(acc[c * 8 + 7] * inv) << 16);
        *(uint4*)(O + c * 8) = w;
    }
}


__device__ __forceinline__ float xmax16(float v) { auto r = __builtin_amdgcn_permlane16_swap(__float_as_uint(v), __float_as_uint(v), false, false); return fmaxf(__uint_as_float(r[0]), __uint_as_float(r[1])); }
__device__ __forceinline__ float xmax32(float v) { auto r = __builtin_amdgcn_permlane32_swap(__float_as_uint(v), __float_as_uint(v), false, false); return fmaxf(__uint_as_float(r[0]), __uint_as_float(r[1])); }
__device__ __forceinline__ float xsum16(float v) { auto r = __builtin_amdgcn_permlane16_swap(__float_as_uint(v), __float_as_uint(v), false, false); return __uint_as_float(r[0]) + __uint_as_float(r[1]); }
__device__ __forceinline__ float xsum32(float v) { auto r = __builtin_amdgcn_permlane32_swap(__float_as_uint(v), __float_as_uint(v), false, false); return __uint_as_float(r[0]) + __uint_as_float(r[1]); }
typedef short s16x4 __attribute__((ext_vector_type(4)));
#define LDS_AS __attribute__((address_space(3)))
template <int TYPE  >
__device__ __forceinline__ void attn_unit(const KP& p, int l, bool lat, int b, int h, int qb, unsigned char* lds) {
    constexpr int NKS = TYPE == 0 ? 3 : 2;
    constexpr int KSTR = TYPE == 0 ? 208 : 144;
    constexpr int VSTR = 160;
    constexpr int KT = 128, MT = KT / 16;
    constexpr int KBUF = KT * KSTR, VBUF = KT * VSTR;
    const int tid = p.tid, wid = tid >> 6, lane = tid & 63, fr = lane & 15, g = lane >> 4;
    const int L = lat ? 2048 : 256, seq0 = lat ? TC + b * 2048 : b * 256;
    const int q0 = qb * 128;
    const int tql = q0 + wid * 16 + fr;
    const int hk = h >> 1;
    bf16x8 qf[NKS];
    {
        const bf16_t* qp = TYPE == 0 ? wsp<bf16_t>(p, W_QMLA) + (size_t)(seq0 + tql) * 384 + h * 96 : wsp<bf16_t>(p, W_QSWA) + (size_t)(seq0 + tql) * 256 + h * 64;
#pragma unroll
        for (int ks = 0; ks < NKS; ks++) qf[ks] = *(const bf16x8*)(qp + ks * 32 + g * 8);
    }
    const float sc2 = (TYPE == 0 ? 0.10206207261596577f : 0.125f) * 1.4426950408889634f;
    float m2 = TYPE == 0 ? -1e30f : p.in[I_SINK][l * 4 + h] * 1.4426950408889634f;
    float lsum = (TYPE == 1 && g == 0) ? 1.f : 0.f;
    f32x4 oacc[4];
#pragma unroll
    for (int i = 0; i < 4; i++) oacc[i] = (f32x4){0.f, 0.f, 0.f, 0.f};
    int j0 = 0, j1 = L;
    if (TYPE == 1 && lat) { j0 = q0 - 128; if (j0 < 0) j0 = 0; j1 = q0 + 256; if (j1 > L) j1 = L; }
    const int nt0 = (j1 - j0) / KT, nt = nt0 + (lat ? 512 / KT : 0);
    uint4 ra0, ra1, ra2, ra3, ra4, rb0, rb1, rb2, rb3, rb4;
    auto tile_ptrs = [&](int it, const bf16_t*& kb, int& kstr, const bf16_t*& pb, const bf16_t*& vb, int& vstr) __attribute__((always_inline)) {
        if (it < nt0) {
            const size_t t0 = (size_t)seq0 + j0 + it * KT;
            if (TYPE == 0) { kb = wsp<bf16_t>(p, W_KVX) + t0 * 512 + h * 128; kstr = 512; pb = wsp<bf16_t>(p, W_KPE) + t0 * 32; vb = kb + 64; vstr = 512; }
            else { kb = wsp<bf16_t>(p, W_KSWA) + t0 * 128 + hk * 64; kstr = 128; pb = nullptr; vb = wsp<bf16_t>(p, W_VSWA) + t0 * 128 + hk * 64; vstr = 128; }
        } else {
            const size_t t0 = (size_t)l * 2048 + b * 512 + (it - nt0) * KT;
            if (TYPE == 0) { kb = wsp<bf16_t>(p, W_KVC) + t0 * 512 + h * 128; kstr = 512; pb = wsp<bf16_t>(p, W_KPEC) + t0 * 32; vb = kb + 64; vstr = 512; }
            else { kb = wsp<bf16_t>(p, W_KSWC) + t0 * 128 + hk * 64; kstr = 128; pb = nullptr; vb = wsp<bf16_t>(p, W_VSWC) + t0 * 128 + hk * 64; vstr = 128; }
        }
    };
#define ATT_GLOAD(R0, R1, R2, R3, R4, it_) do { const bf16_t* kb_; const bf16_t* pb_; const bf16_t* vb_; int ks_, vs_; tile_ptrs((it_), kb_, ks_, pb_, vb_, vs_); \
        R0 = *(const uint4*)(kb_ + (size_t)(tid >> 3) * ks_ + (tid & 7) * 8); R1 = *(const uint4*)(kb_ + (size_t)(64 + (tid >> 3)) * ks_ + (tid & 7) * 8); \
        R2 = *(const uint4*)(vb_ + (size_t)(tid >> 3) * vs_ + (tid & 7) * 8); R3 = *(const uint4*)(vb_ + (size_t)(64 + (tid >> 3)) * vs_ + (tid & 7) * 8); \
        if (TYPE == 0) R4 = *(const uint4*)(pb_ + (size_t)(tid >> 2) * 32 + (tid & 3) * 8); } while (0)
#define ATT_LSTORE(R0, R1, R2, R3, R4, buf_) do { unsigned char* kd_ = lds + (buf_) * (KBUF + VBUF); unsigned char* vd_ = kd_ + KBUF; \
        *(uint4*)(kd_ + (tid >> 3) * KSTR + (tid & 7) * 16) = R0; *(uint4*)(kd_ + (64 + (tid >> 3)) * KSTR + (tid & 7) * 16) = R1; \
        *(uint4*)(vd_ + (tid >> 3) * VSTR + (tid & 7) * 16) = R2; *(uint4*)(vd_ + (64 + (tid >> 3)) * VSTR + (tid & 7) * 16) = R3; \
        if (TYPE == 0) *(uint4*)(kd_ + (tid >> 2) * KSTR + 128 + (tid & 3) * 16) = R4; } while (0)
    auto compute_tile = [&](int it) __attribute__((always_inline)) {
        const unsigned char* kd = lds + (it & 1) * (KBUF + VBUF);
        const unsigned char* vd = kd + KBUF;
        f32x4 sacc[MT];
#pragma unroll
        for (int mt = 0; mt < MT; mt++) sacc[mt] = (f32x4){0.f, 0.f, 0.f, 0.f};
#pragma unroll
        for (int ks = 0; ks < NKS; ks++)
#pragma unroll
            for (int mt = 0; mt < MT; mt++) {
                bf16x8 a = *(const bf16x8*)(kd + (mt * 16 + fr) * KSTR + ks * 64 + g * 16);
                sacc[mt] = __builtin_amdgcn_mfma_f32_16x16x32_bf16(a, qf[ks], sacc[mt], 0, 0, 0);
            }
        float mx = -3e38f;
        const bool domask = (TYPE == 1) && lat && (it < nt0);
        const int jbase = j0 + it * KT + 4 * g;
#pragma unroll
        for (int mt = 0; mt < MT; mt++)
#pragma unroll
            for (int r = 0; r < 4; r++) {
                float s = sacc[mt][r] * sc2;
                if (domask) { int dlt = tql - (jbase + mt * 16 + r); if (dlt > 128 || dlt < -128) s = -1e30f; }
                sacc[mt][r] = s;
                mx = fmaxf(mx, s);
            }
        mx = xmax16(mx);
        mx = xmax32(mx);
        const float mn = fmaxf(m2, mx);
        const float alpha = __builtin_amdgcn_exp2f(m2 - mn);
        m2 = mn;
        float ps = 0.f;
#pragma unroll
        for (int mt = 0; mt < MT; mt++)
#pragma unroll
            for (int r = 0; r < 4; r++) { float pv = __builtin_amdgcn_exp2f(sacc[mt][r] - mn); sacc[mt][r] = pv; ps += pv; }
        lsum = lsum * alpha + ps;
#pragma unroll
        for (int i = 0; i < 4; i++) oacc[i] *= alpha;
        bf16x8 pf[MT / 2];
#pragma unroll
        for (int s = 0; s < MT / 2; s++) {
            union { unsigned u[4]; bf16x8 v; } cv;
            cv.u[0] = pg8::cvt_pk_bf16(sacc[2 * s][0], sacc[2 * s][1]); cv.u[1] = pg8::cvt_pk_bf16(sacc[2 * s][2], sacc[2 * s][3]);
            cv.u[2] = pg8::cvt_pk_bf16(sacc[2 * s + 1][0], sacc[2 * s + 1][1]); cv.u[3] = pg8::cvt_pk_bf16(sacc[2 * s + 1][2], sacc[2 * s + 1][3]);
            pf[s] = cv.v;
        }
#pragma unroll
        for (int md = 0; md < 4; md++)
#pragma unroll
            for (int s = 0; s < MT / 2; s++) {
                const unsigned char* va = vd + (32 * s + 4 * g + (fr >> 2)) * VSTR + (md * 16 + (fr & 3) * 4) * 2;
                s16x4 lo = __builtin_amdgcn_ds_read_tr16_b64_v4i16((LDS_AS s16x4*)(va));
                s16x4 hi = __builtin_amdgcn_ds_read_tr16_b64_v4i16((LDS_AS s16x4*)(va + 16 * VSTR));
                bf16x8 a;
                a[0] = lo[0]; a[1] = lo[1]; a[2] = lo[2]; a[3] = lo[3]; a[4] = hi[0]; a[5] = hi[1]; a[6] = hi[2]; a[7] = hi[3];
                oacc[md] = __builtin_amdgcn_mfma_f32_16x16x32_bf16(a, pf[s], oacc[md], 0, 0, 0);
            }
    };
    __syncthreads();
    ATT_GLOAD(ra0, ra1, ra2, ra3, ra4, 0);
    ATT_LSTORE(ra0, ra1, ra2, ra3, ra4, 0);
    if (nt > 1) ATT_GLOAD(rb0, rb1, rb2, rb3, rb4, 1);
    __syncthreads();
#pragma unroll 1
    for (int it = 0; it < nt; it += 2) {
        if (it + 2 < nt) ATT_GLOAD(ra0, ra1, ra2, ra3, ra4, it + 2);
        compute_tile(it);
        if (it + 1 < nt) ATT_LSTORE(rb0, rb1, rb2, rb3, rb4, 1);
        __syncthreads();
        if (it + 1 < nt) {
            if (it + 3 < nt) ATT_GLOAD(rb0, rb1, rb2, rb3, rb4, it + 3);
            compute_tile(it + 1);
            if (it + 2 < nt) ATT_LSTORE(ra0, ra1, ra2, ra3, ra4, 0);
            __syncthreads();
        }
    }
    lsum = xsum16(lsum);
    lsum = xsum32(lsum);
    const float inv = 1.f / lsum;
    bf16_t* O = wsp<bf16_t>(p, W_H) + (size_t)(seq0 + tql) * 1024 + (TYPE == 0 ? 0 : 256) + h * 64;
#pragma unroll
    for (int md = 0; md < 4; md++) {
        uint2 w;
        w.x = (unsigned)f2bf(oacc[md][0] * inv) | ((unsigned)f2bf(oacc[md][1] * inv) << 16);
        w.y = (unsigned)f2bf(oacc[md][2] * inv) | ((unsigned)f2bf(oacc[md][3] * inv) << 16);
        *(uint2*)(O + md * 16 + 4 * g) = w;
    }
}

struct GdnCombo { bool lat; int b, dir, h, L, seq0, nch, ubase; };
__device__ __forceinline__ GdnCombo gdn_combo(int cid  ) {
    GdnCombo c;
    c.lat = cid >= 128;
    const int x = c.lat ? cid - 128 : cid;
    c.b = x >> 3; c.dir = (x >> 2) & 1; c.h = x & 3;
    c.L = c.lat ? 2048 : 256; c.seq0 = c.lat ? TC + c.b * 2048 : c.b * 256; c.nch = c.lat ? 32 : 4;
    c.ubase = c.lat ? 512 + x * 32 : x * 4;
    return c;
}
constexpr int G1_SLOT = 64 * 68 * 4 + 512 + 4096;
__device__ __forceinline__ void gdn_g1_unit(const KP& p, int l, int bu  , unsigned char* lds) {
    const int tid = p.tid, wid = tid >> 6, lane = tid & 63, fr = lane & 15, g = lane >> 4;
    const int slot = wid >> 1, half = wid & 1, tl = half * 64 + lane;
    int cid, n0;
    if (bu < 128) { cid = bu; n0 = 0; } else { cid = 128 + ((bu - 128) >> 3); n0 = ((bu - 128) & 7) * 4; }
    const GdnCombo cb = gdn_combo(cid);
    const int n = n0 + slot, nu = cb.ubase + n;
    float* As = (float*)(lds + slot * G1_SLOT);
    float* decs = As + 64 * 68;
    float* betas = decs + 64;
    const bf16_t* GQ = wsp<bf16_t>(p, W_GQ); const bf16_t* GK = wsp<bf16_t>(p, W_GK); const bf16_t* GV = wsp<bf16_t>(p, W_GV);
    const float* GG = wsp<float>(p, W_GG); const float* GBETA = wsp<float>(p, W_GBETA);
    auto tok_of = [&](int c) __attribute__((always_inline)) -> size_t { int pos = n * 64 + c; return (size_t)cb.seq0 + (cb.dir ? cb.L - 1 - pos : pos); };
    __syncthreads();
    if (half == 0) {
        const size_t tk = tok_of(lane);
        float gv = GG[tk * 8 + cb.dir * 4 + cb.h];
#pragma unroll
        for (int o = 1; o < 64; o <<= 1) { float t = __shfl_up(gv, o); if (lane >= o) gv += t; }
        decs[lane] = gv;
        betas[lane] = GBETA[tk * 8 + cb.dir * 4 + cb.h];
    }
    __syncthreads();
    {
        bf16x8 kf[4][2], qf[4][2];
#pragma unroll
        for (int x = 0; x < 4; x++) {
            const size_t tk = tok_of(16 * x + fr);
#pragma unroll
            for (int ks = 0; ks < 2; ks++) {
                kf[x][ks] = *(const bf16x8*)(GK + tk * 256 + cb.h * 64 + ks * 32 + g * 8);
                if (half == 1) qf[x][ks] = *(const bf16x8*)(GQ + tk * 256 + cb.h * 64 + ks * 32 + g * 8);
                else qf[x][ks] = kf[x][ks];
            }
        }
#pragma unroll
        for (int nt = 0; nt < 4; nt++) {
            const int c = 16 * nt + fr;
            const float dc = decs[c], bc = betas[c];
#pragma unroll
            for (int mt = 0; mt < 4; mt++) {
                f32x4 acc = (f32x4){0.f, 0.f, 0.f, 0.f};
#pragma unroll
                for (int ks = 0; ks < 2; ks++) acc = __builtin_amdgcn_mfma_f32_16x16x32_bf16(kf[mt][ks], qf[nt][ks], acc, 0, 0, 0);
                const int s0 = 16 * mt + 4 * g;
                f32x4 ds = *(const f32x4*)(decs + s0);
                f32x4 o;
#pragma unroll
                for (int r = 0; r < 4; r++) {
                    const int s = s0 + r;
                    const float gm = __expf(dc - ds[r]);
                    if (half == 0) o[r] = (s < c) ? bc * acc[r] * gm : 0.f;
                    else o[r] = (s <= c) ? acc[r] * gm : 0.f;
                }
                if (half == 0) *(f32x4*)(As + c * 68 + s0) = o;
                else {
                    uint2 w;
                    w.x = (unsigned)f2bf(o[0]) | ((unsigned)f2bf(o[1]) << 16);
                    w.y = (unsigned)f2bf(o[2]) | ((unsigned)f2bf(o[3]) << 16);
                    *(uint2*)(wsp<bf16_t>(p, W_GAQK) + (size_t)nu * 4096 + c * 64 + 32 * (mt >> 1) + 8 * g + 4 * (mt & 1)) = w;
                }
            }
        }
    }
    __syncthreads();
    float* Tl = betas + 64;
    if (half == 0) {
        const int bi = lane >> 4, j = lane & 15;
        float t[16];
#pragma unroll
        for (int c = 0; c < 16; c++) {
            float s = (c == j) ? 1.f : 0.f;
#pragma unroll
            for (int s2 = 0; s2 < c; s2++) s -= As[(16 * bi + c) * 68 + 16 * bi + s2] * t[s2];
            t[c] = s;
        }
#pragma unroll
        for (int c = 0; c < 16; c++) Tl[(bi * 16 + c) * 16 + j] = t[c];
    }
    __syncthreads();
    {
        f32x4 X[4][4];
#pragma unroll
        for (int i = 0; i < 4; i++) {
#pragma unroll
            for (int r = 0; r < 4; r++) {
                const int row = 16 * i + 4 * g + r;
                const size_t tk = tok_of(row);
                const float sc = half ? betas[row] * __expf(decs[row]) : betas[row];
                const bf16_t* srcp = (half ? GK : GV) + tk * 256 + cb.h * 64 + fr;
#pragma unroll
                for (int nt = 0; nt < 4; nt++) X[i][nt][r] = bf2f(srcp[16 * nt]) * sc;
            }
#pragma unroll
            for (int j = 0; j < 4; j++) {
                if (j < i) {
#pragma unroll
                    for (int ks = 0; ks < 4; ks++) {
                        const float av = -As[(16 * i + fr) * 68 + 16 * j + 4 * g + ks];
#pragma unroll
                        for (int nt = 0; nt < 4; nt++) X[i][nt] = __builtin_amdgcn_mfma_f32_16x16x4f32(av, X[j][nt][ks], X[i][nt], 0, 0, 0);
                    }
                }
            }
            f32x4 Y[4];
#pragma unroll
            for (int nt = 0; nt < 4; nt++) Y[nt] = (f32x4){0.f, 0.f, 0.f, 0.f};
#pragma unroll
            for (int ks = 0; ks < 4; ks++) {
                const float tv = Tl[(i * 16 + fr) * 16 + 4 * g + ks];
#pragma unroll
                for (int nt = 0; nt < 4; nt++) Y[nt] = __builtin_amdgcn_mfma_f32_16x16x4f32(tv, X[i][nt][ks], Y[nt], 0, 0, 0);
            }
#pragma unroll
            for (int nt = 0; nt < 4; nt++) X[i][nt] = Y[nt];
        }
        if (half == 0) {
            bf16_t* dst = wsp<bf16_t>(p, W_GUV) + (size_t)nu * 4096 + lane * 4;
#pragma unroll
            for (int i = 0; i < 4; i++)
#pragma unroll
                for (int nt = 0; nt < 4; nt++) {
                    uint2 w; w.x = pg8::cvt_pk_bf16(X[i][nt][0], X[i][nt][1]); w.y = pg8::cvt_pk_bf16(X[i][nt][2], X[i][nt][3]);
                    *(uint2*)(dst + (nt * 4 + i) * 256) = w;
                }
        } else {
            bf16_t* dst = wsp<bf16_t>(p, W_GW) + (size_t)nu * 4096;
#pragma unroll
            for (int nt = 0; nt < 4; nt++) {
                const int d = 16 * nt + fr;
                const int pcol = 32 * (d >> 5) + 8 * ((d >> 2) & 3) + 4 * ((d >> 4) & 1) + (d & 3);
#pragma unroll
                for (int i = 0; i < 4; i++)
#pragma unroll
                    for (int r = 0; r < 4; r++) dst[(16 * i + 4 * g + r) * 64 + pcol] = f2bf(-X[i][nt][r]);
            }
        }
    }
    {
        const int dkk = tl & 63, chalf = tl >> 6;
        const float dlast = decs[63];
        bf16_t* dst = wsp<bf16_t>(p, W_GKTT) + (size_t)nu * 4096 + dkk * 64 + chalf * 32;
#pragma unroll
        for (int c8 = 0; c8 < 4; c8++) {
            unsigned w[4];
#pragma unroll
            for (int e = 0; e < 8; e += 2) {
                const int c0 = chalf * 32 + c8 * 8 + e;
                float v0 = bf2f(GK[tok_of(c0) * 256 + cb.h * 64 + dkk]) * __expf(dlast - decs[c0]);
                float v1 = bf2f(GK[tok_of(c0 + 1) * 256 + cb.h * 64 + dkk]) * __expf(dlast - decs[c0 + 1]);
                w[e >> 1] = (unsigned)f2bf(v0) | ((unsigned)f2bf(v1) << 16);
            }
            *(uint2*)(dst + 16 * (c8 & 1) + 4 * (c8 >> 1)) = make_uint2(w[0], w[1]);
            *(uint2*)(dst + 16 * (c8 & 1) + 8 + 4 * (c8 >> 1)) = make_uint2(w[2], w[3]);
        }
        if (tl < 64) wsp<float>(p, W_GEDEC)[(size_t)nu * 64 + tl] = __expf(decs[tl]);
        if (tl == 0) wsp<float>(p, W_GTAIL)[nu] = __expf(dlast);
    }
}

constexpr int G2_ROW = 144, G2_MAT = 64 * G2_ROW, G2_UV = 4 * G2_MAT, G2_ED = G2_UV + 8192, G2_BUF = G2_ED + 512, G2_X = 2 * G2_BUF;
__device__ __forceinline__ void gdn_g2_unit(const KP& p, int l, int bu  , unsigned char* lds) {
    const int tid = p.tid, wid = __builtin_amdgcn_readfirstlane(tid >> 6), lane = tid & 63, fr = lane & 15, g = lane >> 4;
    const int cid = (bu < 32) ? 128 + bu : bu - 32;
    const int nb = wid & 3, mh = wid >> 2;
    const GdnCombo cb = gdn_combo(cid);
    const bf16_t* GQ = wsp<bf16_t>(p, W_GQ);
    f32x4 S[4];
    if (cb.lat) {
        const float* st = p.in[I_STATE] + ((((size_t)cb.b * 2 + l) * 2 + cb.dir) * 4 + cb.h) * 4096;
#pragma unroll
        for (int mt = 0; mt < 4; mt++)
#pragma unroll
            for (int r = 0; r < 4; r++) S[mt][r] = st[(16 * mt + 4 * g + r) * 64 + 16 * nb + fr];
    } else {
#pragma unroll
        for (int mt = 0; mt < 4; mt++) S[mt] = (f32x4){0.f, 0.f, 0.f, 0.f};
    }
    bf16_t* OUT = wsp<bf16_t>(p, cb.dir ? W_OB : W_OF);
    const int lrow = tid >> 3, lpart = tid & 7;
    uint4 rw, rq, ra, rk, ru, re; float rtail;
#define G2_GLOAD(n_) do { const size_t nu_ = (size_t)cb.ubase + (n_); \
        rw = *(const uint4*)(wsp<bf16_t>(p, W_GW) + nu_ * 4096 + lrow * 64 + lpart * 8); \
        ra = *(const uint4*)(wsp<bf16_t>(p, W_GAQK) + nu_ * 4096 + lrow * 64 + lpart * 8); \
        rk = *(const uint4*)(wsp<bf16_t>(p, W_GKTT) + nu_ * 4096 + lrow * 64 + lpart * 8); \
        ru = *(const uint4*)(wsp<bf16_t>(p, W_GUV) + nu_ * 4096 + tid * 8); \
        { const int pos_ = (n_) * 64 + lrow; const size_t tk_ = (size_t)cb.seq0 + (cb.dir ? cb.L - 1 - pos_ : pos_); \
          rq = *(const uint4*)(GQ + tk_ * 256 + cb.h * 64 + lpart * 8); } \
        re = *(const uint4*)(wsp<float>(p, W_GEDEC) + nu_ * 64 + (tid & 15) * 4); \
        rtail = wsp<float>(p, W_GTAIL)[nu_]; } while (0)
#define G2_LSTORE(buf_) do { unsigned char* b_ = lds + (buf_) * G2_BUF; \
        *(uint4*)(b_ + lrow * G2_ROW + lpart * 16) = rw; *(uint4*)(b_ + G2_MAT + lrow * G2_ROW + lpart * 16) = rq; \
        *(uint4*)(b_ + 2 * G2_MAT + lrow * G2_ROW + lpart * 16) = ra; *(uint4*)(b_ + 3 * G2_MAT + lrow * G2_ROW + lpart * 16) = rk; \
        *(uint4*)(b_ + G2_UV + tid * 16) = ru; \
        if (tid < 16) *(uint4*)(b_ + G2_ED + tid * 16) = re; if (tid == 16) *(float*)(b_ + G2_ED + 256) = rtail; } while (0)
    __syncthreads();
    G2_GLOAD(0);
    G2_LSTORE(0);
    __syncthreads();
#pragma unroll 1
    for (int n = 0; n < cb.nch; n++) {
        if (n + 1 < cb.nch) G2_GLOAD(n + 1);
        const unsigned char* bb = lds + (n & 1) * G2_BUF;
        bf16x8 sb[2];
#pragma unroll
        for (int s = 0; s < 2; s++) {
            union { unsigned u[4]; bf16x8 v; } cv;
            cv.u[0] = pg8::cvt_pk_bf16(S[2 * s][0], S[2 * s][1]); cv.u[1] = pg8::cvt_pk_bf16(S[2 * s][2], S[2 * s][3]);
            cv.u[2] = pg8::cvt_pk_bf16(S[2 * s + 1][0], S[2 * s + 1][1]); cv.u[3] = pg8::cvt_pk_bf16(S[2 * s + 1][2], S[2 * s + 1][3]);
            sb[s] = cv.v;
        }
        f32x4 uacc[2], oq[2], oa[2];
#pragma unroll
        for (int i = 0; i < 2; i++) {
            const int mt = 2 * mh + i;
            const uint2 uvw = *(const uint2*)(bb + G2_UV + ((nb * 4 + mt) * 64 + lane) * 8);
            uacc[i][0] = __uint_as_float(uvw.x << 16); uacc[i][1] = __uint_as_float(uvw.x & 0xffff0000u);
            uacc[i][2] = __uint_as_float(uvw.y << 16); uacc[i][3] = __uint_as_float(uvw.y & 0xffff0000u);
            oq[i] = (f32x4){0.f, 0.f, 0.f, 0.f};
            oa[i] = (f32x4){0.f, 0.f, 0.f, 0.f};
#pragma unroll
            for (int s = 0; s < 2; s++) {
                const bf16x8 wf = *(const bf16x8*)(bb + (16 * mt + fr) * G2_ROW + s * 64 + g * 16);
                const unsigned char* qrow = bb + G2_MAT + (16 * mt + fr) * G2_ROW + s * 64 + g * 8;
                const uint2 qlo = *(const uint2*)(qrow), qhi = *(const uint2*)(qrow + 32);
                union { uint4 u; bf16x8 v; } qf; qf.u = make_uint4(qlo.x, qlo.y, qhi.x, qhi.y);
                uacc[i] = __builtin_amdgcn_mfma_f32_16x16x32_bf16(wf, sb[s], uacc[i], 0, 0, 0);
                oq[i] = __builtin_amdgcn_mfma_f32_16x16x32_bf16(qf.v, sb[s], oq[i], 0, 0, 0);
            }
        }
        union { uint4 u; bf16x8 v; } uown, uoth;
        uown.u = make_uint4(pg8::cvt_pk_bf16(uacc[0][0], uacc[0][1]), pg8::cvt_pk_bf16(uacc[0][2], uacc[0][3]), pg8::cvt_pk_bf16(uacc[1][0], uacc[1][1]), pg8::cvt_pk_bf16(uacc[1][2], uacc[1][3]));
        *(uint4*)(lds + G2_X + ((nb * 2 + mh) * 64 + lane) * 16) = uown.u;
        __syncthreads();
        uoth.u = *(const uint4*)(lds + G2_X + ((nb * 2 + (1 - mh)) * 64 + lane) * 16);
        bf16x8 ub[2];
        ub[0] = mh == 0 ? uown.v : uoth.v;
        ub[1] = mh == 0 ? uoth.v : uown.v;
        const float tail = *(const float*)(bb + G2_ED + 256);
#pragma unroll
        for (int i = 0; i < 2; i++) {
            const int mt = 2 * mh + i;
#pragma unroll
            for (int s = 0; s < 2; s++) {
                const bf16x8 af = *(const bf16x8*)(bb + 2 * G2_MAT + (16 * mt + fr) * G2_ROW + s * 64 + g * 16);
                oa[i] = __builtin_amdgcn_mfma_f32_16x16x32_bf16(af, ub[s], oa[i], 0, 0, 0);
            }
        }
#pragma unroll
        for (int mt = 0; mt < 4; mt++) {
            S[mt] *= tail;
#pragma unroll
            for (int s = 0; s < 2; s++) {
                const bf16x8 kt = *(const bf16x8*)(bb + 3 * G2_MAT + (16 * mt + fr) * G2_ROW + s * 64 + g * 16);
                S[mt] = __builtin_amdgcn_mfma_f32_16x16x32_bf16(kt, ub[s], S[mt], 0, 0, 0);
            }
        }
#pragma unroll
        for (int i = 0; i < 2; i++) {
            const int mt = 2 * mh + i;
            const f32x4 ed = *(const f32x4*)(bb + G2_ED + (16 * mt + 4 * g) * 4);
#pragma unroll
            for (int r = 0; r < 4; r++) {
                const int pos = n * 64 + 16 * mt + 4 * g + r;
                const size_t tk = (size_t)cb.seq0 + (cb.dir ? cb.L - 1 - pos : pos);
                OUT[tk * 256 + cb.h * 64 + 16 * nb + fr] = f2bf(ed[r] * oq[i][r] + oa[i][r]);
            }
        }
        if (n + 1 < cb.nch) G2_LSTORE((n + 1) & 1);
        __syncthreads();
    }
    if (!cb.lat && mh == 0) {
        float* so = p.out + O_ST + ((((size_t)cb.b * 2 + l) * 2 + cb.dir) * 4 + cb.h) * 4096;
#pragma unroll
        for (int mt = 0; mt < 4; mt++)
#pragma unroll
            for (int r = 0; r < 4; r++) so[(16 * mt + 4 * g + r) * 64 + 16 * nb + fr] = S[mt][r];
    }
}

__device__ __forceinline__ void hyprep_unit(const KP& p, int l, int tu  ) {
    const int tok0 = tu * 32;
    const bool lat = tok0 >= TC;
    const int L = lat ? 2048 : 256;
    const int t0 = lat ? ((tok0 - TC) & 2047) : (tok0 & 255);
    const bf16_t* PROJ = wsp<bf16_t>(p, W_PROJ);
    const float* cw = p.in[I_HCONV] + (size_t)l * 3 * 768;
#pragma unroll 1
    for (int pass = 0; pass < 2; pass++) {
        const int ch = p.tid + 512 * pass;
        if (ch < 768) {
            const float w0 = cw[ch], w1 = cw[768 + ch], w2 = cw[1536 + ch];
            const bf16_t* src = PROJ + (size_t)tok0 * INC + C_HU + ch;
            bf16_t* dst = wsp<bf16_t>(p, ch < 256 ? W_HV : (ch < 512 ? W_HX1 : W_HX2)) + (size_t)(ch & 255) * T + tok0;
            float xr[34];
            xr[0] = (t0 > 0) ? bf2f(src[-INC]) : 0.f;
#pragma unroll
            for (int t = 0; t < 32; t++) xr[t + 1] = bf2f(src[(size_t)t * INC]);
            xr[33] = (t0 + 32 < L) ? bf2f(src[(size_t)32 * INC]) : 0.f;
#pragma unroll
            for (int k8 = 0; k8 < 4; k8++) {
                float y[8];
#pragma unroll
                for (int e = 0; e < 8; e++) { const int t = k8 * 8 + e; y[e] = xr[t] * w0 + xr[t + 1] * w1 + xr[t + 2] * w2; }
                *(uint4*)(dst + k8 * 8) = pack8(y);
            }
        }
    }
}

template <int L, int NBATCH>
__device__ __forceinline__ void hyena_mfma_unit(const KP& p, int l, int c, unsigned char* lds) {
    constexpr int NB = L / 16, HRLEN = L + 48, XOFF = L / 2 + 31, UBL = L + 512, NTW = (L / 256) * NBATCH / 8;
    constexpr bool LAT = (L == 2048);
    const int tid = p.tid, wid = __builtin_amdgcn_readfirstlane(tid >> 6), lane = tid & 63, fr = lane & 15, g = lane >> 4;
    bf16_t* hr = (bf16_t*)lds;
    bf16_t* ubuf = hr + 4 * HRLEN;
    bf16_t* zbuf = ubuf + NBATCH * UBL;
    const bf16_t* HVt = wsp<bf16_t>(p, W_HV) + (size_t)c * T;
    const bf16_t* HX1t = wsp<bf16_t>(p, W_HX1) + (size_t)c * T;
    const bf16_t* HX2t = wsp<bf16_t>(p, W_HX2) + (size_t)c * T;
    bf16_t* YT = wsp<bf16_t>(p, W_YT) + (size_t)c * T;
    const bf16_t* FT = wsp<bf16_t>(p, W_FILT) + (size_t)l * 1179648 + (LAT ? 131072 : 0);
    const int sbase = LAT ? TC : 0;
    __syncthreads();
    { unsigned zz = 0u; asm volatile("" : "+v"(zz)); const uint4 z4 = make_uint4(zz, zz, zz, zz);
      for (int i = tid; i < 2 * NBATCH * UBL / 8; i += NT) ((uint4*)ubuf)[i] = z4; }
    for (int x = tid; x < HRLEN; x += NT) {
#pragma unroll
        for (int o = 0; o < 2; o++) {
            const bf16_t* f = FT + (size_t)(o * 256 + c) * L;
            const int i0 = L + 31 - x, i1 = L + 30 - x;
            hr[(o * 2 + 0) * HRLEN + x] = (i0 >= 0 && i0 < L) ? f[i0] : (bf16_t)0;
            hr[(o * 2 + 1) * HRLEN + x] = (i1 >= 0 && i1 < L) ? f[i1] : (bf16_t)0;
        }
    }
    __syncthreads();
    for (int i = tid; i < NBATCH * L / 8; i += NT) {
        const int bt = i / (L / 8), s8 = i % (L / 8);
        *(uint4*)(ubuf + bt * UBL + 256 + s8 * 8) = *(const uint4*)(HVt + sbase + bt * L + s8 * 8);
    }
    __syncthreads();
    const int i0blk = LAT ? 16 * wid : 0;
    int dlo = -(NB / 2); if (i0blk - NB > dlo) dlo = i0blk - NB;
    int dhi = NB / 2; if (i0blk + 15 < dhi) dhi = i0blk + 15;
    const int P = 1 - (fr & 1);
    const float bias0 = p.in[I_HBIAS][(l * 2 + 0) * 256 + c], bias1 = p.in[I_HBIAS][(l * 2 + 1) * 256 + c];
#pragma unroll 1
    for (int order = 0; order < 2; order++) {
        const bf16_t* hrp = hr + (order * 2 + P) * HRLEN;
        const bf16_t* ub = order == 0 ? ubuf : zbuf;
        f32x4 acc[NTW];
#pragma unroll
        for (int nt = 0; nt < NTW; nt++) acc[nt] = (f32x4){0.f, 0.f, 0.f, 0.f};
#pragma unroll 1
        for (int d = dlo; d <= dhi; d += 2) {
            const int x0 = XOFF - 16 * d - 16 * (g >> 1) + 8 * (g & 1) - fr;
            const unsigned* ap = (const unsigned*)(hrp + (x0 - P));
            union { unsigned u[4]; bf16x8 v; } af;
            af.u[0] = ap[0]; af.u[1] = ap[1]; af.u[2] = ap[2]; af.u[3] = ap[3];
            const int uoff = 16 * (i0blk + fr - d - (g >> 1)) + 8 * (g & 1) + 256;
#pragma unroll
            for (int nt = 0; nt < NTW; nt++) {
                const int bt = LAT ? nt : 2 * wid + nt;
                const bf16x8 bf = *(const bf16x8*)(ub + bt * UBL + uoff);
                acc[nt] = __builtin_amdgcn_mfma_f32_16x16x32_bf16(af.v, bf, acc[nt], 0, 0, 0);
            }
        }
        const int t4 = 16 * (i0blk + fr) + 4 * g;
#pragma unroll
        for (int nt = 0; nt < NTW; nt++) {
            const int bt = LAT ? nt : 2 * wid + nt;
            const uint2 uw = *(const uint2*)(ub + bt * UBL + 256 + t4);
            const uint2 xw = *(const uint2*)((order == 0 ? HX1t : HX2t) + sbase + bt * L + t4);
            const float bias = order == 0 ? bias0 : bias1;
            float o0 = __uint_as_float(xw.x << 16) * (acc[nt][0] + __uint_as_float(uw.x << 16) * bias);
            float o1 = __uint_as_float(xw.x & 0xffff0000u) * (acc[nt][1] + __uint_as_float(uw.x & 0xffff0000u) * bias);
            float o2 = __uint_as_float(xw.y << 16) * (acc[nt][2] + __uint_as_float(uw.y << 16) * bias);
            float o3 = __uint_as_float(xw.y & 0xffff0000u) * (acc[nt][3] + __uint_as_float(uw.y & 0xffff0000u) * bias);
            uint2 w;
            w.x = (unsigned)f2bf(o0) | ((unsigned)f2bf(o1) << 16);
            w.y = (unsigned)f2bf(o2) | ((unsigned)f2bf(o3) << 16);
            if (order == 0) *(uint2*)(zbuf + bt * UBL + 256 + t4) = w;
            else *(uint2*)(YT + sbase + bt * L + t4) = w;
        }
        __syncthreads();
    }
}

__device__ __forceinline__ void yt_transpose_unit(const KP& p, int tu, unsigned char* lds) {
    const int tok0 = tu * 64, tid = p.tid;
    bf16_t* tl = (bf16_t*)lds;
    const bf16_t* YT = wsp<bf16_t>(p, W_YT);
    __syncthreads();
#pragma unroll
    for (int i = 0; i < 4; i++) {
        const int idx = tid + i * 512, c = idx >> 3, part = idx & 7;
        const uint4 v = *(const uint4*)(YT + (size_t)c * T + tok0 + part * 8);
        const unsigned w[4] = {v.x, v.y, v.z, v.w};
#pragma unroll
        for (int e = 0; e < 8; e++) tl[(part * 8 + e) * 264 + c] = (bf16_t)((e & 1) ? (w[e >> 1] >> 16) : (w[e >> 1] & 0xffffu));
    }
    __syncthreads();
    bf16_t* O = wsp<bf16_t>(p, W_H);
#pragma unroll
    for (int i = 0; i < 4; i++) {
        const int idx = tid + i * 512, tk = idx >> 5, cp = idx & 31;
        *(uint4*)(O + (size_t)(tok0 + tk) * 1024 + 768 + cp * 8) = *(const uint4*)(tl + tk * 264 + cp * 8);
    }
}

constexpr size_t W_CTR = W_BAR + 14336;
__device__ __forceinline__ unsigned queue_issue(const KP& p, int ph, int nvb) {
    unsigned nx = 0u;
    if (p.tid == 0) nx = (unsigned)nvb + __hip_atomic_fetch_add((unsigned*)(p.ws + W_CTR) + ph + 32 * p.pad, 1u, __ATOMIC_RELAXED, __HIP_MEMORY_SCOPE_AGENT);
    return nx;
}
__device__ __forceinline__ int queue_get(const KP& p, unsigned nx, unsigned char* lds) {
    volatile __attribute__((address_space(3))) unsigned* w = (volatile __attribute__((address_space(3))) unsigned*)(lds + 131072 + 8);
    __syncthreads();
    if (p.tid == 0) *w = nx;
    __syncthreads();
    return (int)*w;
}

__device__ __forceinline__ void mix_a_phase(const KP& p, int l, int vb, int nvb, unsigned char* lds) {
    unsigned nxq;
    for (int u = vb; u < 32 + 256 + 256 + 256 + 128 + 128 + 128 + 256; u = queue_get(p, nxq, lds)) {
        nxq = queue_issue(p, 2 + 11 * l + 4, nvb);
        int v = u, type, b = 0, x1 = 0, x2 = 0; bool lat = true;
        if (v < 32) { type = 0; x1 = v; }
        else if ((v -= 32) < 256) { type = 1; lat = true; b = v >> 6; x1 = (v >> 4) & 3; x2 = v & 15; }
        else if ((v -= 256) < 256) { type = 3; x1 = v; }
        else if ((v -= 256) < 256) { type = 2; lat = true; b = v >> 6; x1 = (v >> 4) & 3; x2 = v & 15; }
        else if ((v -= 256) < 128) { type = 0; x1 = 32 + v; }
        else if ((v -= 128) < 128) { type = 1; lat = false; b = v >> 3; x1 = (v >> 1) & 3; x2 = v & 1; }
        else if ((v -= 128) < 128) { type = 2; lat = false; b = v >> 3; x1 = (v >> 1) & 3; x2 = v & 1; }
        else { v -= 128; type = 4; x1 = v; }
        KP q = p;
        asm volatile("" : "+v"(q.tid));
        if (type == 0) gdn_g2_unit(q, l, x1, lds);
        else if (type == 1) attn_unit<0>(q, l, lat, b, x1, x2, lds);
        else if (type == 2) attn_unit<1>(q, l, lat, b, x1, x2, lds);
        else if (type == 3) hyena_mfma_unit<2048, 4>(q, l, x1, lds);
        else hyena_mfma_unit<256, 16>(q, l, x1, lds);
    }
}

__device__ __forceinline__ void mix_b_phase(const KP& p, int l, int vb, int nvb, unsigned char* lds) {
    const int wid = p.tid >> 6, lane = p.tid & 63;
    for (int u = vb; u < 192 + 1536; u += nvb) {
        if (u < 192) { yt_transpose_unit(p, u, lds); continue; }
        const size_t tok = (size_t)(u - 192) * 8 + wid;
        const bf16_t* OF = wsp<bf16_t>(p, W_OF); const bf16_t* OB = wsp<bf16_t>(p, W_OB);
        const bf16_t* GZ = wsp<bf16_t>(p, W_GZ);
        bf16_t* O = wsp<bf16_t>(p, W_H);
#pragma unroll
        for (int h = 0; h < 4; h++) {
            float o = bf2f(OF[tok * 256 + h * 64 + lane]) + bf2f(OB[tok * 256 + h * 64 + lane]);
            float ss = wave_sum(o * o);
            float r = rsqrtf(ss * (1.f / 64.f) + EPSV);
            float gz = bf2f(GZ[tok * 256 + h * 64 + lane]);
            O[tok * 1024 + 512 + h * 64 + lane] = f2bf(o * r * p.in[I_GNORM][l * 64 + lane] * siluf(gz));
        }
    }
}

__device__ __forceinline__ void tr_job(const KP& p, int l, int r, unsigned char* lds) {
    if (r < 768) tr_unit(p.in[I_WIN] + (size_t)l * D * INC, wsp<bf16_t>(p, W_WIN) + (size_t)l * INCP * D, D, INC, INCP, r / 48, r % 48, (float*)lds, p.tid);
    else if (r < 1024) { r -= 768; tr_unit(p.in[I_WOUT] + (size_t)l * D * D, wsp<bf16_t>(p, W_WOUT) + (size_t)l * D * D, D, D, D, r / 16, r % 16, (float*)lds, p.tid); }
    else if (r < 2048) { r -= 1024; tr_unit(p.in[I_W1] + (size_t)l * D * DFF, wsp<bf16_t>(p, W_W1) + (size_t)l * DFF * D, D, DFF, DFF, r / 64, r % 64, (float*)lds, p.tid); }
    else if (r < 3072) { r -= 2048; tr_unit(p.in[I_W2] + (size_t)l * DFF * D, wsp<bf16_t>(p, W_W2) + (size_t)l * D * DFF, DFF, D, D, r / 16, r % 16, (float*)lds, p.tid); }
    else { r -= 3072; tr_unit(p.in[I_WUKV] + (size_t)l * 128 * 512, wsp<bf16_t>(p, W_WUKV) + (size_t)l * 512 * 128, 128, 512, 512, r / 8, r % 8, (float*)lds, p.tid); }
}
struct TrDesc { const float* src; bf16_t* dst; int K, N, Npad, kt, nt; };
__device__ __forceinline__ TrDesc tr_desc(const KP& p, int l, int r) {
    TrDesc d;
    if (r < 768) { d.src = p.in[I_WIN] + (size_t)l * D * INC; d.dst = wsp<bf16_t>(p, W_WIN) + (size_t)l * INCP * D; d.K = D; d.N = INC; d.Npad = INCP; d.kt = r / 48; d.nt = r % 48; }
    else if (r < 1024) { r -= 768; d.src = p.in[I_WOUT] + (size_t)l * D * D; d.dst = wsp<bf16_t>(p, W_WOUT) + (size_t)l * D * D; d.K = D; d.N = D; d.Npad = D; d.kt = r / 16; d.nt = r % 16; }
    else if (r < 2048) { r -= 1024; d.src = p.in[I_W1] + (size_t)l * D * DFF; d.dst = wsp<bf16_t>(p, W_W1) + (size_t)l * DFF * D; d.K = D; d.N = DFF; d.Npad = DFF; d.kt = r / 64; d.nt = r % 64; }
    else { r -= 2048; d.src = p.in[I_W2] + (size_t)l * DFF * D; d.dst = wsp<bf16_t>(p, W_W2) + (size_t)l * D * DFF; d.K = DFF; d.N = D; d.Npad = D; d.kt = r / 16; d.nt = r % 16; }
    return d;
}
__device__ __forceinline__ void tr_filler(const KP& p, int l, int jlo, int jhi, int first, int vb, int nvb, unsigned char* lds) {
    if (vb < first) return;
    const int tid = p.tid, stride = nvb - first;
    float* tl = (float*)lds;
    for (int j = jlo + (vb - first); j < jhi; j += 4 * stride) {
        f32x4 v[4][2];
        TrDesc d[4];
#pragma unroll
        for (int q = 0; q < 4; q++) {
            const int jq = (j + q * stride < jhi) ? j + q * stride : j;
            d[q] = tr_desc(p, l, jq);
#pragma unroll
            for (int i = 0; i < 2; i++) {
                const int c = tid + i * 512, k = c >> 4, n = d[q].nt * 64 + (c & 15) * 4;
                v[q][i] = (n < d[q].N) ? *(const f32x4*)(d[q].src + (size_t)(d[q].kt * 64 + k) * d[q].N + n) : (f32x4){0.f, 0.f, 0.f, 0.f};
            }
        }
        __syncthreads();
#pragma unroll
        for (int q = 0; q < 4; q++)
#pragma unroll
            for (int i = 0; i < 2; i++) {
                const int c = tid + i * 512, k = c >> 4, n4 = (c & 15) * 4;
                float* t = tl + q * 64 * 65 + k * 65 + n4;
                t[0] = v[q][i][0]; t[1] = v[q][i][1]; t[2] = v[q][i][2]; t[3] = v[q][i][3];
            }
        __syncthreads();
#pragma unroll
        for (int q = 0; q < 4; q++) {
            const int n = tid >> 3, k8 = (tid & 7) * 8, gn = d[q].nt * 64 + n;
            float f[8];
#pragma unroll
            for (int e = 0; e < 8; e++) f[e] = tl[q * 64 * 65 + (k8 + e) * 65 + n];
            if (gn < d[q].Npad) *(uint4*)(d[q].dst + (size_t)gn * d[q].K + d[q].kt * 64 + k8) = pack8(f);
        }
    }
    __syncthreads();
}

__device__ __forceinline__ void phase_a(const KP& p, int vb, int nvb, unsigned char* lds) {
    for (int u = vb; u < 768 + 32 + 384 + 576 + 416 + 192; u += nvb) {
        int v = u;
        if (v < 768) { tr_job(p, 0, v, lds); continue; }
        v -= 768;
        if (v < 32) { tr_job(p, v >> 4, 3072 + (v & 15), lds); continue; }
        v -= 32;
        if (v < 384) { ada_unit(p, v, (float*)lds); continue; }
        v -= 384;
        if (v < 576) { filt_unit(p, v, (float*)lds); continue; }
        v -= 576;
        if (v < 416) { cachecvt_unit(p, v); continue; }
        v -= 416;
        rope_unit(p, v);
    }
}

__device__ __forceinline__ void phase_b(const KP& p, int vb, int nvb, unsigned char* lds) {
    for (int u = vb; u < 120 + 64; u += nvb) {
        if (u < 120) {
            int idx = u * 512 + p.tid;
            int l = idx / 30720, rem = idx % 30720, r = rem / 6144, e = rem % 6144;
            float s = p.in[I_BADA][l * 6144 + e];
            const float* mp = wsp<float>(p, W_MODP);
#pragma unroll
            for (int ch = 0; ch < 16; ch++) s += mp[((size_t)(ch * 2 + l) * 5 + r) * 6144 + e];
            wsp<float>(p, W_MOD)[idx] = s;
        } else {
            int v = u - 120, l = v >> 5, tt = v & 31, pm = tt & 7, pn = tt >> 3;
            gemm_tile<EPI_BF16>(wsp<bf16_t>(p, W_CKVC) + (size_t)l * 2048 * 128, 128, wsp<bf16_t>(p, W_WUKV) + (size_t)l * 512 * 128, 128, 128, pm * 256, pn * 128, 512,
                                wsp<bf16_t>(p, W_KVC) + (size_t)l * 2048 * 512, 512, lds, p.tid);
        }
    }
}

constexpr int NPH = 24;
__device__ __forceinline__ void run_phase(const KP& p, int ph, int vb, int nvb, unsigned char* lds) {
    if (ph == 0) { phase_a(p, vb, nvb, lds); return; }
    if (ph == 1) { phase_b(p, vb, nvb, lds); return; }
    const int l = (ph - 2) / 11, s = (ph - 2) % 11;
    const float* MODl = nullptr; (void)MODl;
    switch (s) {
    case 0:
        if (l == 0) resnorm_phase(p, p.in[I_XP], p.in[I_XS], nullptr, nullptr, 0, 0, p.in[I_GPREMIX], 1024, 0, 0, vb, nvb);
        break;
    case 1:
        gemm8_phase(wsp<bf16_t>(p, W_H), wsp<bf16_t>(p, W_WIN) + (size_t)l * INCP * D, T, INCP, D, pg8::EpiBf16<0>{wsp<bf16_t>(p, W_PROJ), INC, INC}, lds, vb, nvb, p.tid);
        if (l == 0) tr_filler(p, 0, 768, 3072, 64, vb, nvb, lds);
        break;
    case 2:
        prep_phase(p, l, vb, nvb);
        for (int u = vb; u < T / 32; u += nvb) hyprep_unit(p, l, u);
        break;
    case 3:
        for (int u = vb; u < 384; u += nvb) { KP q = p; asm volatile("" : "+v"(q.tid)); gdn_g1_unit(q, l, u, lds); }
        for (int u = (vb + 128) % nvb; u < 192; u += nvb) { KP q = p; asm volatile("" : "+v"(q.tid));
            gemm_tile<EPI_BF16>(wsp<bf16_t>(p, W_CKVN), 128, wsp<bf16_t>(p, W_WUKV) + (size_t)l * 512 * 128, 128, 128, (u % 48) * 256, (u / 48) * 128, 512, wsp<bf16_t>(p, W_KVX), 512, lds, q.tid); }
        break;
    case 4: mix_a_phase(p, l, vb, nvb, lds); break;
    case 5: mix_b_phase(p, l, vb, nvb, lds); break;
    case 6:
        gemm8_phase(wsp<bf16_t>(p, W_H), wsp<bf16_t>(p, W_WOUT) + (size_t)l * D * D, T, D, D, pg8::EpiBf16<0>{wsp<bf16_t>(p, W_OP), D, D}, lds, vb, nvb, p.tid);
        if (l == 0) tr_filler(p, 1, 0, 640, 192, vb, nvb, lds);
        break;
    case 7: resnorm_phase(p, nullptr, nullptr, wsp<bf16_t>(p, W_OP), p.in[I_GPOSTMIX] + l * D, 2048, l, p.in[I_GPREMLP] + l * D, 4096, 3072, l, vb, nvb); break;
    case 8: gemm8_phase(wsp<bf16_t>(p, W_H), wsp<bf16_t>(p, W_W1) + (size_t)l * DFF * D, T, DFF, D, pg8::EpiBf16<1>{wsp<bf16_t>(p, W_HID), DFF, DFF}, lds, vb, nvb, p.tid); break;
    case 9:
        gemm8_phase(wsp<bf16_t>(p, W_HID), wsp<bf16_t>(p, W_W2) + (size_t)l * D * DFF, T, D, DFF, pg8::EpiBf16<0>{wsp<bf16_t>(p, W_M), D, D}, lds, vb, nvb, p.tid);
        if (l == 0) tr_filler(p, 1, 640, 3072, 192, vb, nvb, lds);
        break;
    case 10:
        if (l == 0) resnorm_phase(p, nullptr, nullptr, wsp<bf16_t>(p, W_M), p.in[I_GPOSTMLP] + l * D, 5120, l, p.in[I_GPREMIX] + (l + 1) * D, 1024, 0, l + 1, vb, nvb);
        else resnorm_phase(p, nullptr, nullptr, wsp<bf16_t>(p, W_M), p.in[I_GPOSTMLP] + l * D, 5120, l, nullptr, 0, 0, 0, vb, nvb);
        break;
    }
}


#define XB_TMO      128
#define XB_XCNT(j)  (256  + 64 * (j))
#define XB_XSUB(j)  (1280 + 64 * (j))
#define XB_XGEN(j)  (2304 + 64 * (j))
#define XB_TOP      3328
#define XB_TOPGEN   3392
#define XCD_BAR_WORDS 3456
#define XB_SPIN_CAP (1u << 20)
#define LAS3 __attribute__((address_space(3)))
__device__ __forceinline__ unsigned xb_ld(unsigned* p) { return __hip_atomic_load(p, __ATOMIC_RELAXED, __HIP_MEMORY_SCOPE_AGENT); }
__device__ __forceinline__ unsigned xb_add(unsigned* p, unsigned v) { return __hip_atomic_fetch_add(p, v, __ATOMIC_RELAXED, __HIP_MEMORY_SCOPE_AGENT); }
__device__ __forceinline__ unsigned xb_xcc_id() { return (unsigned)__builtin_amdgcn_s_getreg((3 << 11) | 20) & 0xFu; }
#define XB_SPIN(cond, bar) do { unsigned _sp = 0; while (cond) { __builtin_amdgcn_s_sleep(1); \
    if ((++_sp & 255u) == 0u) { if (xb_ld(&(bar)[XB_TMO])) break; if (_sp > XB_SPIN_CAP) { atomicAdd(&(bar)[XB_TMO], 1u); break; } } } } while (0)
struct XcdBarrier { unsigned* bar; unsigned x; volatile LAS3 unsigned* st; };
__device__ __forceinline__ XcdBarrier xcd_barrier_post(unsigned* bar, volatile LAS3 unsigned* st) {
    XcdBarrier b; b.bar = bar; b.x = xb_xcc_id(); b.st = st;
    if (threadIdx.x == 0) (void)xb_add(&bar[XB_XCNT(b.x)], 1u);
    return b;
}
__device__ __forceinline__ void xcd_barrier_complete(unsigned* bar, unsigned x, unsigned& nloc, unsigned& nx) {
    const unsigned G = gridDim.x * gridDim.y * gridDim.z;
    unsigned sum, cnt, mine, sp = 0u;
    for (;;) {
        sum = 0u; cnt = 0u; mine = 0u;
#pragma unroll
        for (unsigned j = 0; j < 16; ++j) { const unsigned c = xb_ld(&bar[XB_XCNT(j)]); sum += c; cnt += (c > 0u) ? 1u : 0u; mine = (j == x) ? c : mine; }
        if (sum == G) break;
        __builtin_amdgcn_s_sleep(1);
        if ((++sp & 255u) == 0u) { if (xb_ld(&bar[XB_TMO])) break; if (sp > XB_SPIN_CAP) { atomicAdd(&bar[XB_TMO], 1u); break; } }
    }
    nloc = mine > 0u ? mine : 1u; nx = cnt > 0u ? cnt : 1u;
}
__device__ __forceinline__ void xcd_barrier(const XcdBarrier& b) {
    asm volatile("s_waitcnt vmcnt(0)" ::: "memory");
    __syncthreads();
    if (threadIdx.x == 0) {
        unsigned* bar = b.bar;
        __builtin_amdgcn_s_waitcnt(0);
        unsigned nloc = b.st[0], nx = b.st[1];
        if (nloc == 0u) { xcd_barrier_complete(bar, b.x, nloc, nx); b.st[0] = nloc; b.st[1] = nx; }
        const unsigned old = xb_add(&bar[XB_XSUB(b.x)], 1u);
        const unsigned gen = old / nloc;
        if (old + 1u == (gen + 1u) * nloc) {
            __builtin_amdgcn_fence(__ATOMIC_RELEASE, "agent");
            asm volatile("s_waitcnt vmcnt(0)" ::: "memory");
            const unsigned og = xb_add(&bar[XB_TOP], 1u);
            const unsigned tg = og / nx;
            if (og + 1u == (tg + 1u) * nx) xb_add(&bar[XB_TOPGEN], 1u);
            else XB_SPIN(xb_ld(&bar[XB_TOPGEN]) == tg, bar);
            __builtin_amdgcn_fence(__ATOMIC_ACQUIRE, "agent");
            xb_add(&bar[XB_XGEN(b.x)], 1u);
            asm volatile("s_waitcnt vmcnt(0)" ::: "memory");
        } else {
            XB_SPIN(xb_ld(&bar[XB_XGEN(b.x)]) == gen, bar);
            __builtin_amdgcn_fence(__ATOMIC_ACQUIRE, "agent");
            asm volatile("s_waitcnt vmcnt(0)" ::: "memory");
        }
    }
    __syncthreads();
}

__global__ void __launch_bounds__(NT) trunk_kernel(KP p) {
    __shared__ __attribute__((aligned(16))) unsigned char lds[131072 + 16];
    cg::grid_group grid = cg::this_grid();
    volatile LAS3 unsigned* st = (volatile LAS3 unsigned*)(lds + 131072);
    if (threadIdx.x == 0) { st[0] = 0u; st[1] = 0u; st[2] = 0u; st[3] = 0u; }
    __syncthreads();
    XcdBarrier xb = xcd_barrier_post((unsigned*)(p.ws + W_BAR), st);
    int rep = 0;
    for (int ph = p.ph_lo; ph < p.ph_hi; ph++) {
        KP q = p;
        q.tid = threadIdx.x;
        q.pad = rep;
        asm volatile("" : "+v"(q.tid));
        asm volatile("" : "+s"(q.ws), "+s"(q.out));
        run_phase(q, ph, blockIdx.x, gridDim.x, lds);
        if (ph + 1 < p.ph_hi) {
            if (ph == p.ph_lo && !rep) grid.sync();
            else xcd_barrier(xb);
        }
#ifdef PROBE_REPEAT
        if (PROBE_REPEAT(ph) && !rep) { rep = 1; ph--; } else rep = 0;
#endif
    }
}

extern "C" void kernel_launch(void* const* d_in, const int* in_sizes, int n_in, void* d_out, int out_size, void* d_ws, size_t ws_size, hipStream_t stream) {
    static int grid_blocks = 0;
    if (!grid_blocks) {
        int dev = 0, cus = 0, per_cu = 0;
        hipGetDevice(&dev);
        hipDeviceGetAttribute(&cus, hipDeviceAttributeMultiprocessorCount, dev);
        hipOccupancyMaxActiveBlocksPerMultiprocessor(&per_cu, trunk_kernel, NT, 0);
        if (per_cu < 1) per_cu = 1;
        if (per_cu > 1) per_cu = 1;
        grid_blocks = cus * per_cu;
    }
    KP p{};
    for (int i = 0; i < N_IN; i++) p.in[i] = (const float*)d_in[i];
    p.out = (float*)d_out;
    p.ws = (unsigned char*)d_ws;
    p.ph_lo = 0; p.ph_hi = NPH;
    (void)hipMemsetAsync((unsigned char*)d_ws + W_BAR, 0, 16384, stream);
    void* args[] = {&p};
    hipError_t e = hipLaunchCooperativeKernel((void*)trunk_kernel, dim3(grid_blocks), dim3(NT), args, 0, stream);
    if (e != hipSuccess) fprintf(stderr, "cooperative launch failed: %s (grid %d)\n", hipGetErrorString(e), grid_blocks);
}
```

Before: 1.578 ms.

## Fold adaLN reduction into phase 0, drop phase, unroll phase loop, reload kernargs

The adaLN modulation GEMV is restructured: each unit now covers the full 1024-deep reduction for 64 output columns, doing an in-LDS reduction across 8 wave slices and adding the bias directly. This removes the separate partial-sum phase and one grid-wide barrier. The leftover KV up-projection tiles from that phase move into an existing later phase. The phase loop is fully unrolled, input pointers are re-read from the kernarg segment to cut register pressure, and the work queue fetch is merged into one synchronous step. Costs: ada units now redundantly compute SiLU over all 5120 conditioning values, and code size grows from unrolling.

```diff
diff --git a/kernel.hip b/kernel.hip
--- a/kernel.hip
+++ b/kernel.hip
@@ -80,8 +80,13 @@
     unsigned char* ws;
     int ph_lo, ph_hi;
     int tid, pad;
+    int zoff, pad2;
 };
 
+__device__ __forceinline__ const float* pin(const KP& p, int i) {
+    const char* kp = (const char*)__builtin_amdgcn_kernarg_segment_ptr();
+    return *(const float* const*)(kp + i * 8 + p.zoff);
+}
 __device__ __forceinline__ float bf2f(bf16_t v) { return __uint_as_float(((unsigned)v) << 16); }
 __device__ __forceinline__ bf16_t f2bf(float f) {
     unsigned u = __float_as_uint(f);
@@ -127,23 +132,34 @@
     __syncthreads();
 }
 
-__device__ __forceinline__ void ada_unit(const KP& p, int u, float* lds) {
-    const int l = u / 192, rem = u % 192, chunk = rem / 12, eb = rem % 12, tid = p.tid, e = eb * 512 + tid;
+__device__ __forceinline__ void ada_unit(const KP& p, int u  , float* lds) {
+    const int l = u / 96, e0 = (u % 96) * 64, tid = p.tid, col = tid & 63, ds = tid >> 6;
+    float* sc = lds;
+    float* red = lds + 5120;
+    __syncthreads();
+    for (int i = tid; i < 5120; i += NT) {
+        const int r = i >> 10, d = i & 1023;
+        const float x = (r == 0) ? pin(p, I_CCTX)[d] : pin(p, I_C)[(r - 1) * 1024 + d];
+        sc[i] = x / (1.f + __expf(-x));
+    }
+    __syncthreads();
+    float a0 = 0, a1 = 0, a2 = 0, a3 = 0, a4 = 0;
+    const float* w = pin(p, I_WADA) + ((size_t)l * 1024 + ds * 128) * 6144 + e0 + col;
+    const float* s = sc + ds * 128;
+#pragma unroll 16
+    for (int d = 0; d < 128; d++) {
+        const float wv = w[(size_t)d * 6144];
+        a0 += s[d] * wv; a1 += s[1024 + d] * wv; a2 += s[2048 + d] * wv; a3 += s[3072 + d] * wv; a4 += s[4096 + d] * wv;
+    }
+    red[(ds * 5 + 0) * 64 + col] = a0; red[(ds * 5 + 1) * 64 + col] = a1; red[(ds * 5 + 2) * 64 + col] = a2; red[(ds * 5 + 3) * 64 + col] = a3; red[(ds * 5 + 4) * 64 + col] = a4;
+    __syncthreads();
     if (tid < 320) {
-        int r = tid >> 6, d = tid & 63;
-        float x = (r == 0) ? p.in[I_CCTX][chunk * 64 + d] : p.in[I_C][(r - 1) * 1024 + chunk * 64 + d];
-        lds[r * 64 + d] = x / (1.f + __expf(-x));
-    }
-    __syncthreads();
-    float a0 = 0, a1 = 0, a2 = 0, a3 = 0, a4 = 0;
-    const float* w = p.in[I_WADA] + ((size_t)l * 1024 + chunk * 64) * 6144 + e;
-#pragma unroll 8
-    for (int d = 0; d < 64; d++) {
-        float wv = w[(size_t)d * 6144];
-        a0 += lds[d] * wv; a1 += lds[64 + d] * wv; a2 += lds[128 + d] * wv; a3 += lds[192 + d] * wv; a4 += lds[256 + d] * wv;
-    }
-    float* mp = wsp<float>(p, W_MODP) + ((size_t)(chunk * 2 + l) * 5) * 6144 + e;
-    mp[0] = a0; mp[6144] = a1; mp[2 * 6144] = a2; mp[3 * 6144] = a3; mp[4 * 6144] = a4;
+        const int r = tid >> 6;
+        float t = pin(p, I_BADA)[l * 6144 + e0 + col];
+#pragma unroll
+        for (int k = 0; k < 8; k++) t += red[(k * 5 + r) * 64 + col];
+        wsp<float>(p, W_MOD)[(size_t)(l * 5 + r) * 6144 + e0 + col] = t;
+    }
     __syncthreads();
 }
 
@@ -157,7 +173,7 @@
     const float tj = (float)j;
     const float t01 = tj / (float)(L - 1);
     const float w = 6.283185307179586f * tj / (float)L;
-    const float* w1 = p.in[I_HW1] + (size_t)l * 17 * 64;
+    const float* w1 = pin(p, I_HW1) + (size_t)l * 17 * 64;
     float s = t01 * w1[lane];
 #pragma unroll
     for (int b = 0; b < 8; b++) {
@@ -166,17 +182,17 @@
         s += __cosf(a) * w1[(1 + b) * 64 + lane];
         s += -__sinf(a) * w1[(9 + b) * 64 + lane];
     }
-    s += p.in[I_HB1][l * 64 + lane];
-    h1[lane] = __sinf(p.in[I_HFREQ][(l * 2 + 0) * 64 + lane] * s);
-    __syncthreads();
-    const float* w2 = p.in[I_HW2] + (size_t)l * 64 * 64;
+    s += pin(p, I_HB1)[l * 64 + lane];
+    h1[lane] = __sinf(pin(p, I_HFREQ)[(l * 2 + 0) * 64 + lane] * s);
+    __syncthreads();
+    const float* w2 = pin(p, I_HW2) + (size_t)l * 64 * 64;
     float s2 = 0;
 #pragma unroll 8
     for (int i = 0; i < 64; i++) s2 += h1[i] * w2[i * 64 + lane];
-    s2 += p.in[I_HB2][l * 64 + lane];
-    h2[lane] = __sinf(p.in[I_HFREQ][(l * 2 + 1) * 64 + lane] * s2);
-    __syncthreads();
-    const float* w3 = p.in[I_HW3] + (size_t)l * 64 * 512;
+    s2 += pin(p, I_HB2)[l * 64 + lane];
+    h2[lane] = __sinf(pin(p, I_HFREQ)[(l * 2 + 1) * 64 + lane] * s2);
+    __syncthreads();
+    const float* w3 = pin(p, I_HW3) + (size_t)l * 64 * 512;
     const float dist = fabsf(tj - (float)(L / 2)) / (float)(L / 2);
     float* stage = lds + 1024 + wid * 512;
 #pragma unroll
@@ -185,7 +201,7 @@
         float a = 0;
 #pragma unroll 8
         for (int i = 0; i < 64; i++) a += h2[i] * w3[i * 512 + col];
-        stage[col] = a * __expf(-dist * fabsf(p.in[I_HDECAY][l * 512 + col]));
+        stage[col] = a * __expf(-dist * fabsf(pin(p, I_HDECAY)[l * 512 + col]));
     }
     __syncthreads();
     {
@@ -203,10 +219,10 @@
 
 __device__ __forceinline__ void cachecvt_unit(const KP& p, int u) {
     const float* src; bf16_t* dst; int Wd; int uu = u;
-    if (uu < 128) { src = p.in[I_CCKV]; dst = wsp<bf16_t>(p, W_CKVC); Wd = 128; }
-    else if (uu < 160) { uu -= 128; src = p.in[I_CKPE]; dst = wsp<bf16_t>(p, W_KPEC); Wd = 32; }
-    else if (uu < 288) { uu -= 160; src = p.in[I_CSK]; dst = wsp<bf16_t>(p, W_KSWC); Wd = 128; }
-    else { uu -= 288; src = p.in[I_CSV]; dst = wsp<bf16_t>(p, W_VSWC); Wd = 128; }
+    if (uu < 128) { src = pin(p, I_CCKV); dst = wsp<bf16_t>(p, W_CKVC); Wd = 128; }
+    else if (uu < 160) { uu -= 128; src = pin(p, I_CKPE); dst = wsp<bf16_t>(p, W_KPEC); Wd = 32; }
+    else if (uu < 288) { uu -= 160; src = pin(p, I_CSK); dst = wsp<bf16_t>(p, W_KSWC); Wd = 128; }
+    else { uu -= 288; src = pin(p, I_CSV); dst = wsp<bf16_t>(p, W_VSWC); Wd = 128; }
 #pragma unroll
     for (int i = 0; i < 8; i++) {
         int idx = uu * 4096 + i * 512 + p.tid;
@@ -595,7 +611,7 @@
     const bf16_t* PROJ = wsp<bf16_t>(p, W_PROJ);
     const float* RA = wsp<float>(p, W_ROPEA); const float* RB = wsp<float>(p, W_ROPEB);
     {
-        const float* cw = p.in[I_GCONV] + (size_t)l * 3 * 768;
+        const float* cw = pin(p, I_GCONV) + (size_t)l * 3 * 768;
         bf16_t* GQ = wsp<bf16_t>(p, W_GQ);
         static_assert(W_GK == W_GQ + (size_t)T * 256 * 2 && W_GV == W_GK + (size_t)T * 256 * 2, "GQ/GK/GV must be contiguous");
         run_task<2>(T * 96 / NT, vb, nvb, tid,
@@ -633,7 +649,7 @@
                 for (int e = 0; e < 8; e++) ss += x[e] * x[e];
                 ss += __shfl_xor(ss, 1); ss += __shfl_xor(ss, 2); ss += __shfl_xor(ss, 4); ss += __shfl_xor(ss, 8);
                 const float rs = rsqrtf(ss * (1.f / 128.f) + EPSV);
-                const float* gw = p.in[I_KVNORM] + l * 128 + grp * 8;
+                const float* gw = pin(p, I_KVNORM) + l * 128 + grp * 8;
 #pragma unroll
                 for (int e = 0; e < 8; e++) x[e] = x[e] * rs * gw[e];
                 *(uint4*)(CKVN + (size_t)tok * 128 + grp * 8) = pack8(x);
@@ -679,9 +695,9 @@
             [&](int idx, const Ld2& d) __attribute__((always_inline)) { float a[8], bb[8], go[8], bo[8]; unpack8(d.a, a); unpack8(d.b, bb);
 #pragma unroll
                 for (int e = 0; e < 8; e++) {
-                    const float xx = a[e] + p.in[I_GDT][l * 8 + e];
+                    const float xx = a[e] + pin(p, I_GDT)[l * 8 + e];
                     const float sp = xx > 20.f ? xx : __logf(1.f + __expf(xx));
-                    go[e] = -__expf(p.in[I_GALOG][l * 8 + e]) * sp;
+                    go[e] = -__expf(pin(p, I_GALOG)[l * 8 + e]) * sp;
                     bo[e] = 1.f / (1.f + __expf(-bb[e]));
                 }
                 *(f32x4*)(GG + (size_t)idx * 8) = (f32x4){go[0], go[1], go[2], go[3]}; *(f32x4*)(GG + (size_t)idx * 8 + 4) = (f32x4){go[4], go[5], go[6], go[7]};
@@ -784,7 +800,7 @@
     }
 #pragma unroll
     for (int d = 0; d < 64; d++) acc[d] = 0.f;
-    float m = p.in[I_SINK][l * 4 + h], lsum = 1.f;
+    float m = pin(p, I_SINK)[l * 4 + h], lsum = 1.f;
     if (lat) {
         int jlo = qblk * 64 - 128; if (jlo < 0) jlo = 0;
         int jhi = qblk * 64 + 64 + 128; if (jhi > L) jhi = L;
@@ -834,7 +850,7 @@
         for (int ks = 0; ks < NKS; ks++) qf[ks] = *(const bf16x8*)(qp + ks * 32 + g * 8);
     }
     const float sc2 = (TYPE == 0 ? 0.10206207261596577f : 0.125f) * 1.4426950408889634f;
-    float m2 = TYPE == 0 ? -1e30f : p.in[I_SINK][l * 4 + h] * 1.4426950408889634f;
+    float m2 = TYPE == 0 ? -1e30f : pin(p, I_SINK)[l * 4 + h] * 1.4426950408889634f;
     float lsum = (TYPE == 1 && g == 0) ? 1.f : 0.f;
     f32x4 oacc[4];
 #pragma unroll
@@ -1131,7 +1147,7 @@
     const bf16_t* GQ = wsp<bf16_t>(p, W_GQ);
     f32x4 S[4];
     if (cb.lat) {
-        const float* st = p.in[I_STATE] + ((((size_t)cb.b * 2 + l) * 2 + cb.dir) * 4 + cb.h) * 4096;
+        const float* st = pin(p, I_STATE) + ((((size_t)cb.b * 2 + l) * 2 + cb.dir) * 4 + cb.h) * 4096;
 #pragma unroll
         for (int mt = 0; mt < 4; mt++)
 #pragma unroll
@@ -1248,7 +1264,7 @@
     const int L = lat ? 2048 : 256;
     const int t0 = lat ? ((tok0 - TC) & 2047) : (tok0 & 255);
     const bf16_t* PROJ = wsp<bf16_t>(p, W_PROJ);
-    const float* cw = p.in[I_HCONV] + (size_t)l * 3 * 768;
+    const float* cw = pin(p, I_HCONV) + (size_t)l * 3 * 768;
 #pragma unroll 1
     for (int pass = 0; pass < 2; pass++) {
         const int ch = p.tid + 512 * pass;
@@ -1308,7 +1324,7 @@
     int dlo = -(NB / 2); if (i0blk - NB > dlo) dlo = i0blk - NB;
     int dhi = NB / 2; if (i0blk + 15 < dhi) dhi = i0blk + 15;
     const int P = 1 - (fr & 1);
-    const float bias0 = p.in[I_HBIAS][(l * 2 + 0) * 256 + c], bias1 = p.in[I_HBIAS][(l * 2 + 1) * 256 + c];
+    const float bias0 = pin(p, I_HBIAS)[(l * 2 + 0) * 256 + c], bias1 = pin(p, I_HBIAS)[(l * 2 + 1) * 256 + c];
 #pragma unroll 1
     for (int order = 0; order < 2; order++) {
         const bf16_t* hrp = hr + (order * 2 + P) * HRLEN;
@@ -1374,23 +1390,16 @@
 }
 
 constexpr size_t W_CTR = W_BAR + 14336;
-__device__ __forceinline__ unsigned queue_issue(const KP& p, int ph, int nvb) {
-    unsigned nx = 0u;
-    if (p.tid == 0) nx = (unsigned)nvb + __hip_atomic_fetch_add((unsigned*)(p.ws + W_CTR) + ph + 32 * p.pad, 1u, __ATOMIC_RELAXED, __HIP_MEMORY_SCOPE_AGENT);
-    return nx;
-}
-__device__ __forceinline__ int queue_get(const KP& p, unsigned nx, unsigned char* lds) {
+__device__ __forceinline__ int queue_next(const KP& p, int ph, int nvb, unsigned char* lds) {
     volatile __attribute__((address_space(3))) unsigned* w = (volatile __attribute__((address_space(3))) unsigned*)(lds + 131072 + 8);
     __syncthreads();
-    if (p.tid == 0) *w = nx;
+    if (p.tid == 0) *w = (unsigned)nvb + __hip_atomic_fetch_add((unsigned*)(p.ws + W_CTR) + ph + 32 * p.pad, 1u, __ATOMIC_RELAXED, __HIP_MEMORY_SCOPE_AGENT);
     __syncthreads();
     return (int)*w;
 }
 
 __device__ __forceinline__ void mix_a_phase(const KP& p, int l, int vb, int nvb, unsigned char* lds) {
-    unsigned nxq;
-    for (int u = vb; u < 32 + 256 + 256 + 256 + 128 + 128 + 128 + 256; u = queue_get(p, nxq, lds)) {
-        nxq = queue_issue(p, 2 + 11 * l + 4, nvb);
+    for (int u = vb; u < 32 + 256 + 256 + 256 + 128 + 128 + 128 + 256; u = queue_next(p, 1 + 11 * l + 4, nvb, lds)) {
         int v = u, type, b = 0, x1 = 0, x2 = 0; bool lat = true;
         if (v < 32) { type = 0; x1 = v; }
         else if ((v -= 32) < 256) { type = 1; lat = true; b = v >> 6; x1 = (v >> 4) & 3; x2 = v & 15; }
@@ -1424,25 +1433,25 @@
             float ss = wave_sum(o * o);
             float r = rsqrtf(ss * (1.f / 64.f) + EPSV);
             float gz = bf2f(GZ[tok * 256 + h * 64 + lane]);
-            O[tok * 1024 + 512 + h * 64 + lane] = f2bf(o * r * p.in[I_GNORM][l * 64 + lane] * siluf(gz));
+            O[tok * 1024 + 512 + h * 64 + lane] = f2bf(o * r * pin(p, I_GNORM)[l * 64 + lane] * siluf(gz));
         }
     }
 }
 
 __device__ __forceinline__ void tr_job(const KP& p, int l, int r, unsigned char* lds) {
-    if (r < 768) tr_unit(p.in[I_WIN] + (size_t)l * D * INC, wsp<bf16_t>(p, W_WIN) + (size_t)l * INCP * D, D, INC, INCP, r / 48, r % 48, (float*)lds, p.tid);
-    else if (r < 1024) { r -= 768; tr_unit(p.in[I_WOUT] + (size_t)l * D * D, wsp<bf16_t>(p, W_WOUT) + (size_t)l * D * D, D, D, D, r / 16, r % 16, (float*)lds, p.tid); }
-    else if (r < 2048) { r -= 1024; tr_unit(p.in[I_W1] + (size_t)l * D * DFF, wsp<bf16_t>(p, W_W1) + (size_t)l * DFF * D, D, DFF, DFF, r / 64, r % 64, (float*)lds, p.tid); }
-    else if (r < 3072) { r -= 2048; tr_unit(p.in[I_W2] + (size_t)l * DFF * D, wsp<bf16_t>(p, W_W2) + (size_t)l * D * DFF, DFF, D, D, r / 16, r % 16, (float*)lds, p.tid); }
-    else { r -= 3072; tr_unit(p.in[I_WUKV] + (size_t)l * 128 * 512, wsp<bf16_t>(p, W_WUKV) + (size_t)l * 512 * 128, 128, 512, 512, r / 8, r % 8, (float*)lds, p.tid); }
+    if (r < 768) tr_unit(pin(p, I_WIN) + (size_t)l * D * INC, wsp<bf16_t>(p, W_WIN) + (size_t)l * INCP * D, D, INC, INCP, r / 48, r % 48, (float*)lds, p.tid);
+    else if (r < 1024) { r -= 768; tr_unit(pin(p, I_WOUT) + (size_t)l * D * D, wsp<bf16_t>(p, W_WOUT) + (size_t)l * D * D, D, D, D, r / 16, r % 16, (float*)lds, p.tid); }
+    else if (r < 2048) { r -= 1024; tr_unit(pin(p, I_W1) + (size_t)l * D * DFF, wsp<bf16_t>(p, W_W1) + (size_t)l * DFF * D, D, DFF, DFF, r / 64, r % 64, (float*)lds, p.tid); }
+    else if (r < 3072) { r -= 2048; tr_unit(pin(p, I_W2) + (size_t)l * DFF * D, wsp<bf16_t>(p, W_W2) + (size_t)l * D * DFF, DFF, D, D, r / 16, r % 16, (float*)lds, p.tid); }
+    else { r -= 3072; tr_unit(pin(p, I_WUKV) + (size_t)l * 128 * 512, wsp<bf16_t>(p, W_WUKV) + (size_t)l * 512 * 128, 128, 512, 512, r / 8, r % 8, (float*)lds, p.tid); }
 }
 struct TrDesc { const float* src; bf16_t* dst; int K, N, Npad, kt, nt; };
 __device__ __forceinline__ TrDesc tr_desc(const KP& p, int l, int r) {
     TrDesc d;
-    if (r < 768) { d.src = p.in[I_WIN] + (size_t)l * D * INC; d.dst = wsp<bf16_t>(p, W_WIN) + (size_t)l * INCP * D; d.K = D; d.N = INC; d.Npad = INCP; d.kt = r / 48; d.nt = r % 48; }
-    else if (r < 1024) { r -= 768; d.src = p.in[I_WOUT] + (size_t)l * D * D; d.dst = wsp<bf16_t>(p, W_WOUT) + (size_t)l * D * D; d.K = D; d.N = D; d.Npad = D; d.kt = r / 16; d.nt = r % 16; }
-    else if (r < 2048) { r -= 1024; d.src = p.in[I_W1] + (size_t)l * D * DFF; d.dst = wsp<bf16_t>(p, W_W1) + (size_t)l * DFF * D; d.K = D; d.N = DFF; d.Npad = DFF; d.kt = r / 64; d.nt = r % 64; }
-    else { r -= 2048; d.src = p.in[I_W2] + (size_t)l * DFF * D; d.dst = wsp<bf16_t>(p, W_W2) + (size_t)l * D * DFF; d.K = DFF; d.N = D; d.Npad = D; d.kt = r / 16; d.nt = r % 16; }
+    if (r < 768) { d.src = pin(p, I_WIN) + (size_t)l * D * INC; d.dst = wsp<bf16_t>(p, W_WIN) + (size_t)l * INCP * D; d.K = D; d.N = INC; d.Npad = INCP; d.kt = r / 48; d.nt = r % 48; }
+    else if (r < 1024) { r -= 768; d.src = pin(p, I_WOUT) + (size_t)l * D * D; d.dst = wsp<bf16_t>(p, W_WOUT) + (size_t)l * D * D; d.K = D; d.N = D; d.Npad = D; d.kt = r / 16; d.nt = r % 16; }
+    else if (r < 2048) { r -= 1024; d.src = pin(p, I_W1) + (size_t)l * D * DFF; d.dst = wsp<bf16_t>(p, W_W1) + (size_t)l * DFF * D; d.K = D; d.N = DFF; d.Npad = DFF; d.kt = r / 64; d.nt = r % 64; }
+    else { r -= 2048; d.src = pin(p, I_W2) + (size_t)l * DFF * D; d.dst = wsp<bf16_t>(p, W_W2) + (size_t)l * D * DFF; d.K = DFF; d.N = D; d.Npad = D; d.kt = r / 16; d.nt = r % 16; }
     return d;
 }
 __device__ __forceinline__ void tr_filler(const KP& p, int l, int jlo, int jhi, int first, int vb, int nvb, unsigned char* lds) {
@@ -1485,14 +1494,14 @@
 }
 
 __device__ __forceinline__ void phase_a(const KP& p, int vb, int nvb, unsigned char* lds) {
-    for (int u = vb; u < 768 + 32 + 384 + 576 + 416 + 192; u += nvb) {
+    for (int u = vb; u < 192 + 768 + 32 + 576 + 416 + 192; u += nvb) {
         int v = u;
+        if (v < 192) { ada_unit(p, v, (float*)lds); continue; }
+        v -= 192;
         if (v < 768) { tr_job(p, 0, v, lds); continue; }
         v -= 768;
         if (v < 32) { tr_job(p, v >> 4, 3072 + (v & 15), lds); continue; }
         v -= 32;
-        if (v < 384) { ada_unit(p, v, (float*)lds); continue; }
-        v -= 384;
         if (v < 576) { filt_unit(p, v, (float*)lds); continue; }
         v -= 576;
         if (v < 416) { cachecvt_unit(p, v); continue; }
@@ -1501,33 +1510,14 @@
     }
 }
 
-__device__ __forceinline__ void phase_b(const KP& p, int vb, int nvb, unsigned char* lds) {
-    for (int u = vb; u < 120 + 64; u += nvb) {
-        if (u < 120) {
-            int idx = u * 512 + p.tid;
-            int l = idx / 30720, rem = idx % 30720, r = rem / 6144, e = rem % 6144;
-            float s = p.in[I_BADA][l * 6144 + e];
-            const float* mp = wsp<float>(p, W_MODP);
-#pragma unroll
-            for (int ch = 0; ch < 16; ch++) s += mp[((size_t)(ch * 2 + l) * 5 + r) * 6144 + e];
-            wsp<float>(p, W_MOD)[idx] = s;
-        } else {
-            int v = u - 120, l = v >> 5, tt = v & 31, pm = tt & 7, pn = tt >> 3;
-            gemm_tile<EPI_BF16>(wsp<bf16_t>(p, W_CKVC) + (size_t)l * 2048 * 128, 128, wsp<bf16_t>(p, W_WUKV) + (size_t)l * 512 * 128, 128, 128, pm * 256, pn * 128, 512,
-                                wsp<bf16_t>(p, W_KVC) + (size_t)l * 2048 * 512, 512, lds, p.tid);
-        }
-    }
-}
-
-constexpr int NPH = 24;
+constexpr int NPH = 23;
 __device__ __forceinline__ void run_phase(const KP& p, int ph, int vb, int nvb, unsigned char* lds) {
     if (ph == 0) { phase_a(p, vb, nvb, lds); return; }
-    if (ph == 1) { phase_b(p, vb, nvb, lds); return; }
-    const int l = (ph - 2) / 11, s = (ph - 2) % 11;
+    const int l = (ph - 1) / 11, s = (ph - 1) % 11;
     const float* MODl = nullptr; (void)MODl;
     switch (s) {
     case 0:
-        if (l == 0) resnorm_phase(p, p.in[I_XP], p.in[I_XS], nullptr, nullptr, 0, 0, p.in[I_GPREMIX], 1024, 0, 0, vb, nvb);
+        if (l == 0) resnorm_phase(p, pin(p, I_XP), pin(p, I_XS), nullptr, nullptr, 0, 0, pin(p, I_GPREMIX), 1024, 0, 0, vb, nvb);
         break;
     case 1:
         gemm8_phase(wsp<bf16_t>(p, W_H), wsp<bf16_t>(p, W_WIN) + (size_t)l * INCP * D, T, INCP, D, pg8::EpiBf16<0>{wsp<bf16_t>(p, W_PROJ), INC, INC}, lds, vb, nvb, p.tid);
@@ -1539,8 +1529,10 @@
         break;
     case 3:
         for (int u = vb; u < 384; u += nvb) { KP q = p; asm volatile("" : "+v"(q.tid)); gdn_g1_unit(q, l, u, lds); }
-        for (int u = (vb + 128) % nvb; u < 192; u += nvb) { KP q = p; asm volatile("" : "+v"(q.tid));
-            gemm_tile<EPI_BF16>(wsp<bf16_t>(p, W_CKVN), 128, wsp<bf16_t>(p, W_WUKV) + (size_t)l * 512 * 128, 128, 128, (u % 48) * 256, (u / 48) * 128, 512, wsp<bf16_t>(p, W_KVX), 512, lds, q.tid); }
+        for (int u = (vb + 128) % nvb; u < 224; u += nvb) { KP q = p; asm volatile("" : "+v"(q.tid));
+            if (u < 192) gemm_tile<EPI_BF16>(wsp<bf16_t>(p, W_CKVN), 128, wsp<bf16_t>(p, W_WUKV) + (size_t)l * 512 * 128, 128, 128, (u % 48) * 256, (u / 48) * 128, 512, wsp<bf16_t>(p, W_KVX), 512, lds, q.tid);
+            else { const int tt = u - 192; gemm_tile<EPI_BF16>(wsp<bf16_t>(p, W_CKVC) + (size_t)l * 2048 * 128, 128, wsp<bf16_t>(p, W_WUKV) + (size_t)l * 512 * 128, 128, 128, (tt & 7) * 256, (tt >> 3) * 128, 512,
+                                wsp<bf16_t>(p, W_KVC) + (size_t)l * 2048 * 512, 512, lds, q.tid); } }
         break;
     case 4: mix_a_phase(p, l, vb, nvb, lds); break;
     case 5: mix_b_phase(p, l, vb, nvb, lds); break;
@@ -1548,15 +1540,15 @@
         gemm8_phase(wsp<bf16_t>(p, W_H), wsp<bf16_t>(p, W_WOUT) + (size_t)l * D * D, T, D, D, pg8::EpiBf16<0>{wsp<bf16_t>(p, W_OP), D, D}, lds, vb, nvb, p.tid);
         if (l == 0) tr_filler(p, 1, 0, 640, 192, vb, nvb, lds);
         break;
-    case 7: resnorm_phase(p, nullptr, nullptr, wsp<bf16_t>(p, W_OP), p.in[I_GPOSTMIX] + l * D, 2048, l, p.in[I_GPREMLP] + l * D, 4096, 3072, l, vb, nvb); break;
+    case 7: resnorm_phase(p, nullptr, nullptr, wsp<bf16_t>(p, W_OP), pin(p, I_GPOSTMIX) + l * D, 2048, l, pin(p, I_GPREMLP) + l * D, 4096, 3072, l, vb, nvb); break;
     case 8: gemm8_phase(wsp<bf16_t>(p, W_H), wsp<bf16_t>(p, W_W1) + (size_t)l * DFF * D, T, DFF, D, pg8::EpiBf16<1>{wsp<bf16_t>(p, W_HID), DFF, DFF}, lds, vb, nvb, p.tid); break;
     case 9:
         gemm8_phase(wsp<bf16_t>(p, W_HID), wsp<bf16_t>(p, W_W2) + (size_t)l * D * DFF, T, D, DFF, pg8::EpiBf16<0>{wsp<bf16_t>(p, W_M), D, D}, lds, vb, nvb, p.tid);
         if (l == 0) tr_filler(p, 1, 640, 3072, 192, vb, nvb, lds);
         break;
     case 10:
-        if (l == 0) resnorm_phase(p, nullptr, nullptr, wsp<bf16_t>(p, W_M), p.in[I_GPOSTMLP] + l * D, 5120, l, p.in[I_GPREMIX] + (l + 1) * D, 1024, 0, l + 1, vb, nvb);
-        else resnorm_phase(p, nullptr, nullptr, wsp<bf16_t>(p, W_M), p.in[I_GPOSTMLP] + l * D, 5120, l, nullptr, 0, 0, 0, vb, nvb);
+        if (l == 0) resnorm_phase(p, nullptr, nullptr, wsp<bf16_t>(p, W_M), pin(p, I_GPOSTMLP) + l * D, 5120, l, pin(p, I_GPREMIX) + (l + 1) * D, 1024, 0, l + 1, vb, nvb);
+        else resnorm_phase(p, nullptr, nullptr, wsp<bf16_t>(p, W_M), pin(p, I_GPOSTMLP) + l * D, 5120, l, nullptr, 0, 0, 0, vb, nvb);
         break;
     }
 }
@@ -1631,6 +1623,7 @@
     if (threadIdx.x == 0) { st[0] = 0u; st[1] = 0u; st[2] = 0u; st[3] = 0u; }
     __syncthreads();
     XcdBarrier xb = xcd_barrier_post((unsigned*)(p.ws + W_BAR), st);
+#ifdef PROBE_REPEAT
     int rep = 0;
     for (int ph = p.ph_lo; ph < p.ph_hi; ph++) {
         KP q = p;
@@ -1638,15 +1631,29 @@
         q.pad = rep;
         asm volatile("" : "+v"(q.tid));
         asm volatile("" : "+s"(q.ws), "+s"(q.out));
-        run_phase(q, ph, blockIdx.x, gridDim.x, lds);
-        if (ph + 1 < p.ph_hi) {
-            if (ph == p.ph_lo && !rep) grid.sync();
+        q.zoff = 0; asm volatile("" : "+s"(q.zoff));
+        int vbq = blockIdx.x, nvbq = gridDim.x; asm volatile("" : "+s"(vbq), "+s"(nvbq));
+        run_phase(q, ph, vbq, nvbq, lds);
+        if (ph + 1 < p.ph_hi) xcd_barrier(xb);
+        if (PROBE_REPEAT(ph) && !rep) { rep = 1; ph--; } else rep = 0;
+    }
+#else
+#pragma unroll
+    for (int ph = 0; ph < NPH; ph++) {
+        KP q = p;
+        q.tid = threadIdx.x;
+        asm volatile("" : "+v"(q.tid));
+        asm volatile("" : "+s"(q.ws), "+s"(q.out));
+        q.zoff = 0; asm volatile("" : "+s"(q.zoff));
+        int vbq = blockIdx.x, nvbq = gridDim.x; asm volatile("" : "+s"(vbq), "+s"(nvbq));
+        run_phase(q, ph, vbq, nvbq, lds);
+        if (ph + 1 < NPH) {
+            int hh = q.ph_hi; asm volatile("" : "+s"(hh));
+            if (hh > 4096) grid.sync();
             else xcd_barrier(xb);
         }
-#ifdef PROBE_REPEAT
-        if (PROBE_REPEAT(ph) && !rep) { rep = 1; ph--; } else rep = 0;
+    }
 #endif
-    }
 }
 
 extern "C" void kernel_launch(void* const* d_in, const int* in_sizes, int n_in, void* d_out, int out_size, void* d_ws, size_t ws_size, hipStream_t stream) {
```

After: 1.494 ms. 5.4% less time.
